# Optimization experiments

Hardware: AMD Instinct MI355X
Metric: run time of the kernel (lower is better)

## Reference

```python
"""Hybrid diffusion / flow-matching backbone over latent tokens with an un-noised context prefix.

Inputs:  x (BATCH, SEQ, D_MODEL) noisy latent tokens on a GRID_W-wide grid (row = t // GRID_W, col = t % GRID_W),
         c (BATCH, D_MODEL) per-sample conditioning, ctx (BATCH, CTX_LEN, D_MODEL) context tokens,
         c_ctx (D_MODEL,) learned context modulation vector, plus all layer weights.
Layers:  even -> bidirectional RG-LRU head group || bidirectional S5 head group (one input / one output projection);
         odd  -> multi-head latent attention (low-rank q / kv, decoupled 2-D axial rotary key).
         Every branch carries a SiLU gate path; adaLN shift/scale/gate per sub-layer; RMSNorm pre-norm.
Output:  (BATCH, SEQ, D_MODEL) final-RMSNormed latent stream.
"""
import math
import jax
import jax.numpy as jnp
from jax import lax

D_MODEL = 1024
BATCH = 8
SEQ = 2048
DEPTH = 4

CTX_LEN = 256
GRID_W = 64
N_EVEN = (DEPTH + 1) // 2
N_ODD = DEPTH // 2
NORM_EPS = 1e-6
F32 = jnp.float32

LRU_WIDTH = D_MODEL
LRU_HEADS = 8
LRU_HEAD_DIM = LRU_WIDTH // LRU_HEADS
LRU_CONV = 4
LRU_C = 8.0

S5_WIDTH = D_MODEL // 2
S5_GROUP = 16
S5_GROUPS = S5_WIDTH // S5_GROUP
S5_STATE = 64
S5_DT_MIN = 1e-3
S5_DT_MAX = 1e-1

EVEN_SPLITS = (LRU_WIDTH, 2 * LRU_WIDTH, 2 * LRU_WIDTH + S5_WIDTH)
EVEN_IN = 2 * LRU_WIDTH + 2 * S5_WIDTH
EVEN_MIX = LRU_WIDTH + S5_WIDTH

MLA_HEADS = 8
MLA_Q_RANK = 384
MLA_KV_RANK = 256
MLA_NOPE = 128
MLA_ROPE = 64
MLA_V = 128
MLA_WIDTH = MLA_HEADS * MLA_V
MLA_SPLITS = (MLA_Q_RANK, MLA_Q_RANK + MLA_KV_RANK, MLA_Q_RANK + MLA_KV_RANK + MLA_ROPE)
MLA_IN = MLA_Q_RANK + MLA_KV_RANK + MLA_ROPE + MLA_WIDTH
MLA_SCALE = 1.0 / math.sqrt(MLA_NOPE + MLA_ROPE)
ROPE_AXIS = MLA_ROPE // 2
ROPE_BASE = 10000.0
Q_BLOCK = 128


def rmsnorm(x, g):
    xf = x.astype(F32)
    y = xf * lax.rsqrt(jnp.mean(xf * xf, axis=-1, keepdims=True) + NORM_EPS)
    return (y * g.astype(F32)).astype(x.dtype)


def modulation(cond, w, b):
    return jnp.split(jax.nn.silu(cond) @ w + b, 3, axis=-1)


def dwconv_centred(u, w, b):
    L = u.shape[1]
    up = jnp.pad(u, ((0, 0), (LRU_CONV // 2, LRU_CONV - 1 - LRU_CONV // 2), (0, 0)))
    out = b
    for k in range(LRU_CONV):
        out = out + up[:, k:k + L] * w[k]
    return out


def _real_combine(e1, e2):
    a1, b1 = e1
    a2, b2 = e2
    return a1 * a2, a2 * b1 + b2


def real_scan(a, b, h0, reverse):
    a_cum, h = lax.associative_scan(_real_combine, (a, b), reverse=reverse, axis=1)
    if h0 is not None:
        h = h + a_cum * h0[:, None]
    return h


def _complex_combine(e1, e2):
    ar1, ai1, br1, bi1 = e1
    ar2, ai2, br2, bi2 = e2
    return (ar1 * ar2 - ai1 * ai2, ar1 * ai2 + ai1 * ar2,
            ar2 * br1 - ai2 * bi1 + br2, ar2 * bi1 + ai2 * br1 + bi2)


def complex_scan(a_re, a_im, b_re, b_im, h0, reverse):
    a_re = jnp.broadcast_to(a_re, b_re.shape)
    a_im = jnp.broadcast_to(a_im, b_re.shape)
    ar, ai, hr, hi = lax.associative_scan(_complex_combine, (a_re, a_im, b_re, b_im), reverse=reverse, axis=1)
    if h0 is not None:
        h0r, h0i = h0[0][:, None], h0[1][:, None]
        hr, hi = hr + ar * h0r - ai * h0i, hi + ar * h0i + ai * h0r
    return hr, hi


def rglru_coeffs(u, wr, br, wi, bi, lam):
    uh = u.reshape(*u.shape[:-1], LRU_HEADS, LRU_HEAD_DIM)
    r = jax.nn.sigmoid(jnp.einsum('blhi,hij->blhj', uh, wr.astype(F32)).reshape(u.shape) + br.astype(F32))
    i = jax.nn.sigmoid(jnp.einsum('blhi,hij->blhj', uh, wi.astype(F32)).reshape(u.shape) + bi.astype(F32))
    log_a = -LRU_C * r * jax.nn.softplus(-lam.astype(F32))
    a = jnp.exp(log_a)
    b = jnp.sqrt(-jnp.expm1(2.0 * log_a)) * (i * u)
    return a, b


def rglru_mix(x_ctx, x_lat, conv_w, conv_b, wr, br, wi, bi, lam, with_ctx):
    u_ctx = dwconv_centred(x_ctx, conv_w, conv_b).astype(F32)
    u_lat = dwconv_centred(x_lat, conv_w, conv_b).astype(F32)
    hs_ctx, hs_lat = [], []
    for d, rev in enumerate((False, True)):
        a_c, b_c = rglru_coeffs(u_ctx, wr[d], br[d], wi[d], bi[d], lam[d])
        h_c = real_scan(a_c, b_c, None, rev)
        h0 = h_c[:, 0] if rev else h_c[:, -1]
        a_l, b_l = rglru_coeffs(u_lat, wr[d], br[d], wi[d], bi[d], lam[d])
        hs_lat.append(real_scan(a_l, b_l, h0, rev))
        hs_ctx.append(h_c)
    y_lat = hs_lat[0] + hs_lat[1]
    y_ctx = hs_ctx[0] + hs_ctx[1] if with_ctx else None
    return y_ctx, y_lat


def s5_discretise(lam_re, lam_im, log_dt, b_re, b_im):
    lam_re = lam_re.astype(F32)
    lam_im = lam_im.astype(F32)
    dt = jnp.exp(log_dt.astype(F32))
    mag = jnp.exp(lam_re * dt)
    ab_re = mag * jnp.cos(lam_im * dt)
    ab_im = mag * jnp.sin(lam_im * dt)
    den = lam_re * lam_re + lam_im * lam_im
    nr = ab_re - 1.0
    f_re = (nr * lam_re + ab_im * lam_im) / den
    f_im = (ab_im * lam_re - nr * lam_im) / den
    b_re = b_re.astype(F32)
    b_im = b_im.astype(F32)
    bb_re = f_re[..., None] * b_re - f_im[..., None] * b_im
    bb_im = f_re[..., None] * b_im + f_im[..., None] * b_re
    return ab_re, ab_im, bb_re, bb_im


def s5_mix(u_ctx, u_lat, lam_re, lam_im, log_dt, b_re, b_im, c_re, c_im, d_skip, glu_w, glu_b, with_ctx):
    dtype = u_lat.dtype
    uc = u_ctx.astype(F32).reshape(*u_ctx.shape[:-1], S5_GROUPS, S5_GROUP)
    ul = u_lat.astype(F32).reshape(*u_lat.shape[:-1], S5_GROUPS, S5_GROUP)
    ys_ctx, ys_lat = [], []
    for d, rev in enumerate((False, True)):
        ab_re, ab_im, bb_re, bb_im = s5_discretise(lam_re[d], lam_im[d], log_dt[d], b_re[d], b_im[d])
        cr, ci = c_re[d].astype(F32), c_im[d].astype(F32)
        hc_re, hc_im = complex_scan(ab_re, ab_im,
                                    jnp.einsum('blgh,gph->blgp', uc, bb_re),
                                    jnp.einsum('blgh,gph->blgp', uc, bb_im), None, rev)
        idx = 0 if rev else -1
        hl_re, hl_im = complex_scan(ab_re, ab_im,
                                    jnp.einsum('blgh,gph->blgp', ul, bb_re),
                                    jnp.einsum('blgh,gph->blgp', ul, bb_im),
                                    (hc_re[:, idx], hc_im[:, idx]), rev)
        ys_lat.append(jnp.einsum('ghp,blgp->blgh', cr, hl_re) - jnp.einsum('ghp,blgp->blgh', ci, hl_im))
        if with_ctx:
            ys_ctx.append(jnp.einsum('ghp,blgp->blgh', cr, hc_re) - jnp.einsum('ghp,blgp->blgh', ci, hc_im))

    def finish(ys, u):
        y = ys[0] + ys[1] + d_skip.astype(F32) * u
        y = jax.nn.gelu(y.reshape(*y.shape[:2], S5_WIDTH)).astype(dtype)
        return y * jax.nn.sigmoid(y @ glu_w + glu_b)

    y_lat = finish(ys_lat, ul)
    y_ctx = finish(ys_ctx, uc) if with_ctx else None
    return y_ctx, y_lat


def even_mix(h_ctx, h_lat, w_in, conv_w, conv_b, wr, br, wi, bi, lam, lam_re, lam_im, log_dt,
             b_re, b_im, c_re, c_im, d_skip, glu_w, glu_b, w_out, with_ctx):
    xa_c, ga_c, ub_c, gb_c = jnp.split(h_ctx @ w_in, EVEN_SPLITS, axis=-1)
    xa_l, ga_l, ub_l, gb_l = jnp.split(h_lat @ w_in, EVEN_SPLITS, axis=-1)
    ya_c, ya_l = rglru_mix(xa_c, xa_l, conv_w, conv_b, wr, br, wi, bi, lam, with_ctx)
    yb_c, yb_l = s5_mix(ub_c, ub_l, lam_re, lam_im, log_dt, b_re, b_im, c_re, c_im, d_skip, glu_w, glu_b, with_ctx)

    def merge(ya, ga, yb, gb):
        return jnp.concatenate([ya.astype(ga.dtype) * jax.nn.silu(ga), yb * jax.nn.silu(gb)], axis=-1) @ w_out

    out_lat = merge(ya_l, ga_l, yb_l, gb_l)
    out_ctx = merge(ya_c, ga_c, yb_c, gb_c) if with_ctx else None
    return out_ctx, out_lat


def axial_rope(n_tokens):
    rows = n_tokens // GRID_W
    row = jnp.repeat(jnp.arange(rows, dtype=F32), GRID_W)
    col = jnp.tile(jnp.arange(GRID_W, dtype=F32), rows)
    inv = ROPE_BASE ** (-jnp.arange(0, ROPE_AXIS, 2, dtype=F32) / ROPE_AXIS)
    ang = jnp.concatenate([row[:, None] * inv, col[:, None] * inv], axis=-1)
    return jnp.cos(ang), jnp.sin(ang)


def apply_rope(x, cos, sin):
    x1, x2 = jnp.split(x.astype(F32), 2, axis=-1)
    return jnp.concatenate([x1 * cos - x2 * sin, x2 * cos + x1 * sin], axis=-1).astype(x.dtype)


def attend(qn, qr, kn, kr, v):
    s = jnp.einsum('bqhd,bkhd->bhqk', qn, kn) + jnp.einsum('bqhr,bkr->bhqk', qr, kr)
    p = jax.nn.softmax(s.astype(F32) * MLA_SCALE, axis=-1)
    return jnp.einsum('bhqk,bkhd->bqhd', p.astype(v.dtype), v)


def mla_mix(h_ctx, h_lat, w_in, q_norm, w_uq, kv_norm, w_ukv, w_out, with_ctx):
    def project(h):
        cq, ckv, kr, gate = jnp.split(h @ w_in, MLA_SPLITS, axis=-1)
        q = (rmsnorm(cq, q_norm) @ w_uq).reshape(*h.shape[:2], MLA_HEADS, MLA_NOPE + MLA_ROPE)
        kv = (rmsnorm(ckv, kv_norm) @ w_ukv).reshape(*h.shape[:2], MLA_HEADS, MLA_NOPE + MLA_V)
        return q[..., :MLA_NOPE], q[..., MLA_NOPE:], kv[..., :MLA_NOPE], kr, kv[..., MLA_NOPE:], gate

    qn_c, qr_c, kn_c, kr_c, v_c, g_c = project(h_ctx)
    qn_l, qr_l, kn_l, kr_l, v_l, g_l = project(h_lat)
    bsz, n_lat = h_lat.shape[0], h_lat.shape[1]
    cos, sin = axial_rope(n_lat)
    qr_l = apply_rope(qr_l, cos[:, None], sin[:, None])
    kr_l = apply_rope(kr_l, cos, sin)
    kn = jnp.concatenate([kn_c, kn_l], axis=1)
    kr = jnp.concatenate([kr_c, kr_l], axis=1)
    v = jnp.concatenate([v_c, v_l], axis=1)
    nb = n_lat // Q_BLOCK
    qn_b = qn_l.reshape(bsz, nb, Q_BLOCK, MLA_HEADS, MLA_NOPE).swapaxes(0, 1)
    qr_b = qr_l.reshape(bsz, nb, Q_BLOCK, MLA_HEADS, MLA_ROPE).swapaxes(0, 1)
    o_l = lax.map(lambda qs: attend(qs[0], qs[1], kn, kr, v), (qn_b, qr_b))
    o_l = o_l.swapaxes(0, 1).reshape(bsz, n_lat, MLA_WIDTH)
    out_lat = (o_l * jax.nn.silu(g_l)) @ w_out
    out_ctx = None
    if with_ctx:
        o_c = attend(qn_c, qr_c, kn_c, kr_c, v_c).reshape(bsz, h_ctx.shape[1], MLA_WIDTH)
        out_ctx = (o_c * jax.nn.silu(g_c)) @ w_out
    return out_ctx, out_lat


def setup_inputs(seed: int = 0) -> dict:
    key = jax.random.key(seed)
    ks = iter(jax.random.split(key, 48))

    def nrm(shape, scale):
        return jax.random.normal(next(ks), shape, F32) * scale

    def gain(shape):
        return 1.0 + nrm(shape, 0.05)

    D = D_MODEL
    G, P, H = S5_GROUPS, S5_STATE, S5_GROUP
    v = jax.random.uniform(next(ks), (N_EVEN, 2, LRU_WIDTH), F32, minval=0.9, maxval=0.999)
    a0 = v ** (1.0 / LRU_C)
    lru_lam = jnp.log(a0) - jnp.log1p(-a0)
    s5_log_dt = jax.random.uniform(next(ks), (N_EVEN, 2, G, P), F32,
                                   minval=math.log(S5_DT_MIN), maxval=math.log(S5_DT_MAX))
    return {
        'x': nrm((BATCH, SEQ, D), 1.0),
        'c': nrm((BATCH, D), 1.0),
        'ctx': nrm((BATCH, CTX_LEN, D), 1.0),
        'c_ctx': nrm((D,), 1.0),
        'norm_g': gain((DEPTH, D)),
        'mod_w': nrm((DEPTH, D, 3 * D), 0.5 * D ** -0.5),
        'mod_b': nrm((DEPTH, 3 * D), 0.01),
        'ev_w_in': nrm((N_EVEN, D, EVEN_IN), D ** -0.5),
        'lru_conv_w': nrm((N_EVEN, LRU_CONV, LRU_WIDTH), LRU_CONV ** -0.5),
        'lru_conv_b': nrm((N_EVEN, LRU_WIDTH), 0.01),
        'lru_wr': nrm((N_EVEN, 2, LRU_HEADS, LRU_HEAD_DIM, LRU_HEAD_DIM), LRU_HEAD_DIM ** -0.5),
        'lru_br': nrm((N_EVEN, 2, LRU_WIDTH), 0.01),
        'lru_wi': nrm((N_EVEN, 2, LRU_HEADS, LRU_HEAD_DIM, LRU_HEAD_DIM), LRU_HEAD_DIM ** -0.5),
        'lru_bi': nrm((N_EVEN, 2, LRU_WIDTH), 0.01),
        'lru_lam': lru_lam,
        's5_lam_re': -0.5 * jnp.exp(nrm((N_EVEN, 2, G, P), 0.05)),
        's5_lam_im': jnp.pi * jnp.arange(P, dtype=F32) + nrm((N_EVEN, 2, G, P), 0.01),
        's5_log_dt': s5_log_dt,
        's5_b_re': nrm((N_EVEN, 2, G, P, H), (2.0 * H) ** -0.5),
        's5_b_im': nrm((N_EVEN, 2, G, P, H), (2.0 * H) ** -0.5),
        's5_c_re': nrm((N_EVEN, 2, G, H, P), P ** -0.5),
        's5_c_im': nrm((N_EVEN, 2, G, H, P), P ** -0.5),
        's5_d': nrm((N_EVEN, G, H), 1.0),
        's5_glu_w': nrm((N_EVEN, S5_WIDTH, S5_WIDTH), S5_WIDTH ** -0.5),
        's5_glu_b': nrm((N_EVEN, S5_WIDTH), 0.01),
        'ev_w_out': nrm((N_EVEN, EVEN_MIX, D), EVEN_MIX ** -0.5),
        'mla_w_in': nrm((N_ODD, D, MLA_IN), D ** -0.5),
        'mla_q_norm': gain((N_ODD, MLA_Q_RANK)),
        'mla_w_uq': nrm((N_ODD, MLA_Q_RANK, MLA_HEADS * (MLA_NOPE + MLA_ROPE)), MLA_Q_RANK ** -0.5),
        'mla_kv_norm': gain((N_ODD, MLA_KV_RANK)),
        'mla_w_ukv': nrm((N_ODD, MLA_KV_RANK, MLA_HEADS * (MLA_NOPE + MLA_V)), MLA_KV_RANK ** -0.5),
        'mla_w_out': nrm((N_ODD, MLA_WIDTH, D), MLA_WIDTH ** -0.5),
        'final_g': gain((D,)),
    }


def reference(x, c, ctx, c_ctx, norm_g, mod_w, mod_b,
              ev_w_in, lru_conv_w, lru_conv_b, lru_wr, lru_br, lru_wi, lru_bi, lru_lam,
              s5_lam_re, s5_lam_im, s5_log_dt, s5_b_re, s5_b_im, s5_c_re, s5_c_im, s5_d,
              s5_glu_w, s5_glu_b, ev_w_out,
              mla_w_in, mla_q_norm, mla_w_uq, mla_kv_norm, mla_w_ukv, mla_w_out,
              final_g):
    ctx_s = ctx
    for l in range(DEPTH):
        with_ctx = l < DEPTH - 1
        sh_l, sc_l, gt_l = modulation(c, mod_w[l], mod_b[l])
        sh_c, sc_c, gt_c = modulation(c_ctx, mod_w[l], mod_b[l])
        n_lat = rmsnorm(x, norm_g[l]) * (1.0 + sc_l[:, None]) + sh_l[:, None]
        n_ctx = rmsnorm(ctx_s, norm_g[l]) * (1.0 + sc_c) + sh_c
        if l % 2 == 0:
            e = l // 2
            o_ctx, o_lat = even_mix(n_ctx, n_lat, ev_w_in[e], lru_conv_w[e], lru_conv_b[e],
                                    lru_wr[e], lru_br[e], lru_wi[e], lru_bi[e], lru_lam[e],
                                    s5_lam_re[e], s5_lam_im[e], s5_log_dt[e], s5_b_re[e], s5_b_im[e],
                                    s5_c_re[e], s5_c_im[e], s5_d[e], s5_glu_w[e], s5_glu_b[e],
                                    ev_w_out[e], with_ctx)
        else:
            o = l // 2
            o_ctx, o_lat = mla_mix(n_ctx, n_lat, mla_w_in[o], mla_q_norm[o], mla_w_uq[o],
                                   mla_kv_norm[o], mla_w_ukv[o], mla_w_out[o], with_ctx)
        x = x + gt_l[:, None] * o_lat
        if with_ctx:
            ctx_s = ctx_s + gt_c * o_ctx
    return rmsnorm(x, final_g)
```

## Files before the change

kernel.hip:

```cpp
#include <hip/hip_runtime.h>
#include <hip/hip_cooperative_groups.h>
#include <cstdio>
#include <cstdint>
#include <cmath>

typedef unsigned short bf16_t;
typedef short bf16x8 __attribute__((ext_vector_type(8)));
typedef float f32x4 __attribute__((ext_vector_type(4)));
typedef unsigned u32x2 __attribute__((ext_vector_type(2)));

constexpr int D = 1024, NB = 8, SEQ = 2048, CTX = 256, SALL = 2304, NTOK = NB * SALL;
constexpr int DEPTH = 4;
constexpr int EVEN_IN = 3072, EVEN_MIX = 1536, S5W = 512, S5G = 32, S5P = 64, S5H = 16;
constexpr int MLA_IN = 1728, QR = 384, KVR = 256, ROPE = 64, NOPE = 128, VD = 128, HEADS = 8, QW = 1536, KVW = 2048;

constexpr size_t OFF_WBF  = 0;
constexpr size_t SZ_WBF   = 40u << 20;
constexpr size_t OFF_MOD  = OFF_WBF + SZ_WBF;
constexpr size_t SZ_MOD   = 4 * 9 * 3072 * 4;
constexpr size_t OFF_MISC = OFF_MOD + ((SZ_MOD + 255) / 256) * 256;
constexpr size_t SZ_MISC  = 256 << 10;
constexpr size_t OFF_CTXS = OFF_MISC + SZ_MISC;
constexpr size_t SZ_CTXS  = (size_t)NB * CTX * D * 4;
constexpr size_t OFF_TAB  = OFF_CTXS + SZ_CTXS;
constexpr size_t SZ_TAB   = 18u << 20;
constexpr size_t OFF_ACT  = OFF_TAB + SZ_TAB;
constexpr size_t SZ_N   = (size_t)NTOK * D * 2;
constexpr size_t E_N    = OFF_ACT;
constexpr size_t E_UB   = E_N + SZ_N;
constexpr size_t E_MRG  = E_UB + (size_t)NTOK * 512 * 2;
constexpr size_t E_F    = E_MRG + (size_t)NTOK * 1536 * 2;
constexpr size_t E_YB   = E_F + (size_t)NTOK * 512 * 2;
constexpr size_t E_END  = E_YB + (size_t)NTOK * 512 * 2;
constexpr size_t O_KV   = OFF_ACT;
constexpr size_t O_N    = OFF_ACT;
constexpr size_t O_CQ   = O_KV + (size_t)NTOK * KVW * 2;
constexpr size_t O_CKV  = O_CQ + (size_t)NTOK * QR * 2;
constexpr size_t O_KR   = O_CKV + (size_t)NTOK * KVR * 2;
constexpr size_t O_MSG  = O_KR + (size_t)NTOK * ROPE * 2;
constexpr size_t O_SSP  = O_MSG + (size_t)NTOK * D * 2;
constexpr size_t O_END  = O_SSP + (size_t)NTOK * 16 * 4;
constexpr size_t OFF_SSX = O_END > E_END ? O_END : E_END;
constexpr size_t OFF_X16 = OFF_SSX + (size_t)NTOK * 16 * 4;
constexpr size_t WS_NEED = OFF_X16 + (size_t)8 * 2048 * 1024 * 2;

constexpr size_t WE_SZ = 3145728 + 1572864 + 262144 + 524288, WO_SZ = 1835008 + 589824 + 524288 + 1048576;
constexpr size_t WE_IN = 0, WE_OUT = 3145728, WE_GLU = WE_OUT + 1572864, WE_LRU = WE_GLU + 262144;
constexpr size_t WO_BASE = 2 * WE_SZ, WO_IN = 0, WO_UQ = 1835008, WO_UKV = WO_UQ + 589824, WO_OUT = WO_UKV + 524288;
constexpr size_t OFF_SHW = OFF_WBF + (2 * WE_SZ + 2 * WO_SZ) * 2;
constexpr size_t OFF_GM = OFF_SHW + 4 * 9 * 3072 * 4;
static_assert(OFF_GM + 4 * 9 * 1024 * 4 <= SZ_WBF, "weights");
constexpr size_t OFF_ROPE = OFF_MISC;
constexpr size_t OFF_BAR  = OFF_MISC + 16384;

struct Params {
    const float* in[33];
    float* xout;
    char* ws;
};

__device__ __forceinline__ bf16_t f2bf(float f) { unsigned u = __float_as_uint(f); u += 0x7fffu + ((u >> 16) & 1u); return (bf16_t)(u >> 16); }
__device__ __forceinline__ float bf2f(bf16_t h) { return __uint_as_float((unsigned)h << 16); }
__device__ __forceinline__ float silu_f(float x) { return x / (1.f + expf(-x)); }
__device__ __forceinline__ float sigmoid_f(float x) { return 1.f / (1.f + expf(-x)); }
__device__ __forceinline__ float gelu_tanh(float x) { return 0.5f * x * (1.f + tanhf(0.7978845608028654f * (x + 0.044715f * x * x * x))); }
__device__ __forceinline__ int row_cond(int r) { int b = r / SALL; int s = r - b * SALL; return s < CTX ? 8 : b; }
__device__ __forceinline__ bf16_t* resid_row(const Params& p, int r) {
    int b = r / SALL, s = r - b * SALL;
    return s < CTX ? (bf16_t*)(p.ws + OFF_CTXS) + (size_t)(b * CTX + s) * D : (bf16_t*)(p.ws + OFF_X16) + (size_t)(b * SEQ + (s - CTX)) * D;
}

constexpr int NTHR = 512;
constexpr int SMEM_BYTES = 163840;

__device__ __forceinline__ unsigned cvtpk(float lo, float hi);
__device__ __forceinline__ unsigned pack2bf(float a, float b) { return (unsigned)f2bf(a) | ((unsigned)f2bf(b) << 16); }
__device__ __forceinline__ void st_bf4(bf16_t* p, f32x4 v) { u32x2 w; w.x = pack2bf(v[0], v[1]); w.y = pack2bf(v[2], v[3]); *(u32x2*)p = w; }
__device__ __forceinline__ f32x4 ld_bf4(const bf16_t* p) { u32x2 w = *(const u32x2*)p; f32x4 v; v[0] = __uint_as_float(w.x << 16); v[1] = __uint_as_float(w.x & 0xffff0000u); v[2] = __uint_as_float(w.y << 16); v[3] = __uint_as_float(w.y & 0xffff0000u); return v; }

typedef unsigned u32x4v __attribute__((ext_vector_type(4)));
__device__ __forceinline__ void st_bf8(bf16_t* p, f32x4 a, f32x4 b) { u32x4v w; w.x = cvtpk(a[0], a[1]); w.y = cvtpk(a[2], a[3]); w.z = cvtpk(b[0], b[1]); w.w = cvtpk(b[2], b[3]); *(u32x4v*)p = w; }
__device__ __forceinline__ void ld_bf8(const bf16_t* p, f32x4& a, f32x4& b) { u32x4v w = *(const u32x4v*)p;
    a[0] = __uint_as_float(w.x << 16); a[1] = __uint_as_float(w.x & 0xffff0000u); a[2] = __uint_as_float(w.y << 16); a[3] = __uint_as_float(w.y & 0xffff0000u);
    b[0] = __uint_as_float(w.z << 16); b[1] = __uint_as_float(w.z & 0xffff0000u); b[2] = __uint_as_float(w.w << 16); b[3] = __uint_as_float(w.w & 0xffff0000u); }
__device__ __forceinline__ float sigmoid_fast(float x) { return __builtin_amdgcn_rcpf(1.f + __builtin_amdgcn_exp2f(-1.4426950408889634f * x)); }
__device__ __forceinline__ float silu_fast(float x) { return x * sigmoid_fast(x); }

struct WDesc { const float* src; const float* kscale; bf16_t* dst; int K, N, Npad, ldw; float scale; };
__device__ __forceinline__ WDesc get_wdesc(const Params& p, int id) {
    bf16_t* wb = (bf16_t*)(p.ws + OFF_WBF); WDesc d; d.kscale = nullptr; d.scale = 1.f;
    if (id < 70) { int e = id / 35, j = id % 35; bf16_t* base = wb + e * WE_SZ;
        if (j == 0) { d.src = p.in[7] + (size_t)e * 1024 * 3072; d.K = 1024; d.N = 3072; d.Npad = 3072; d.ldw = 3072; d.dst = base + WE_IN; }
        else if (j == 1) { d.src = p.in[25] + (size_t)e * 1536 * 1024; d.K = 1536; d.N = 1024; d.Npad = 1024; d.ldw = 1024; d.dst = base + WE_OUT; }
        else if (j == 2) { d.src = p.in[23] + (size_t)e * 512 * 512; d.K = 512; d.N = 512; d.Npad = 512; d.ldw = 512; d.dst = base + WE_GLU; }
        else { int q = j - 3; int h = q & 7, gate = (q >> 3) & 1, dd = q >> 4;
            d.src = p.in[gate ? 12 : 10] + ((size_t)((e * 2 + dd) * 8 + h)) * 16384; d.K = 128; d.N = 128; d.Npad = 128; d.ldw = 128; d.scale = -1.4426950408889634f;
            d.dst = base + WE_LRU + (size_t)h * 512 * 128 + (size_t)((dd * 2 + gate) * 128) * 128; }
    } else { int o = (id - 70) / 4, j = (id - 70) % 4; bf16_t* base = wb + WO_BASE + o * WO_SZ;
        if (j == 0) { d.src = p.in[26] + (size_t)o * 1024 * 1728; d.K = 1024; d.N = 1728; d.Npad = 1792; d.ldw = 1728; d.dst = base + WO_IN; }
        else if (j == 1) { d.src = p.in[28] + (size_t)o * 384 * 1536; d.K = 384; d.N = 1536; d.Npad = 1536; d.ldw = 1536; d.dst = base + WO_UQ; d.kscale = p.in[27] + o * 384; }
        else if (j == 2) { d.src = p.in[30] + (size_t)o * 256 * 2048; d.K = 256; d.N = 2048; d.Npad = 2048; d.ldw = 2048; d.dst = base + WO_UKV; d.kscale = p.in[29] + o * 256; }
        else { d.src = p.in[31] + (size_t)o * 1024 * 1024; d.K = 1024; d.N = 1024; d.Npad = 1024; d.ldw = 1024; d.dst = base + WO_OUT; }
    }
    return d;
}
constexpr int N_WDESC = 78;
__device__ void phase_prep_weights(const Params& p, char* smem) {
    float* tile = (float*)smem;
    int tid_ = threadIdx.x; asm volatile("" : "+v"(tid_)); const int tid = tid_;
    const int kk0 = tid >> 4, c4 = (tid & 15) * 4;
    int id = 0, base = 0; WDesc d = get_wdesc(p, 0); int tk = d.K / 64, nt = tk * (d.Npad / 64);
    int t = blockIdx.x;
    auto seek = [&](int tt) { while (id < N_WDESC && tt >= base + nt) { base += nt; ++id; if (id < N_WDESC) { d = get_wdesc(p, id); tk = d.K / 64; nt = tk * (d.Npad / 64); } } };
    auto ldtile = [&](const WDesc& dd, int k0, int n0, f32x4& v0, f32x4& v1) {
        const int n = n0 + c4; const bool in = n < dd.N;
        v0 = in ? *(const f32x4*)(dd.src + (size_t)(k0 + kk0) * dd.ldw + n) : (f32x4){0.f, 0.f, 0.f, 0.f};
        v1 = in ? *(const f32x4*)(dd.src + (size_t)(k0 + kk0 + 32) * dd.ldw + n) : (f32x4){0.f, 0.f, 0.f, 0.f}; };
    seek(t);
    f32x4 a0, a1; WDesc dc = d; int k0c = 0, n0c = 0; bool have = id < N_WDESC;
    if (have) { int lt = t - base; k0c = (lt % tk) * 64; n0c = (lt / tk) * 64; ldtile(dc, k0c, n0c, a0, a1); }
    while (have) {
        const int tn = t + gridDim.x; seek(tn);
        f32x4 b0 = {0.f, 0.f, 0.f, 0.f}, b1 = {0.f, 0.f, 0.f, 0.f}; WDesc dn = d; int k0n = 0, n0n = 0; const bool haven = id < N_WDESC;
        if (haven) { int lt = tn - base; k0n = (lt % tk) * 64; n0n = (lt / tk) * 64; ldtile(dn, k0n, n0n, b0, b1); }
        const float s0 = (dc.kscale ? dc.kscale[k0c + kk0] * dc.scale : dc.scale), s1 = (dc.kscale ? dc.kscale[k0c + kk0 + 32] * dc.scale : dc.scale);
        __syncthreads();
#pragma unroll
        for (int j = 0; j < 4; ++j) { tile[kk0 * 65 + c4 + j] = a0[j] * s0; tile[(kk0 + 32) * 65 + c4 + j] = a1[j] * s1; }
        __syncthreads();
        { int n = tid >> 3, k8 = (tid & 7) * 8; unsigned w[4];
#pragma unroll
          for (int j = 0; j < 4; ++j) w[j] = cvtpk(tile[(k8 + 2 * j) * 65 + n], tile[(k8 + 2 * j + 1) * 65 + n]);
          uint4 o; o.x = w[0]; o.y = w[1]; o.z = w[2]; o.w = w[3];
          *(uint4*)(dc.dst + (size_t)(n0c + n) * dc.K + k0c + k8) = o; }
        t = tn; have = haven; dc = dn; k0c = k0n; n0c = n0n; a0 = b0; a1 = b1;
    }
    if (blockIdx.x == 0) { float2* tab = (float2*)(p.ws + OFF_ROPE);
        for (int i = tid; i < 1024; i += NTHR) { int pos = i >> 4, f = i & 15; float inv = powf(10000.f, -(float)(2 * f) / 32.f); float ang = (float)pos * inv; tab[i] = make_float2(cosf(ang), sinf(ang)); } }
}

template <int MF> __device__ __forceinline__ void rope_rotate(f32x4 (&acc)[MF][4], int row0, int fr, int fq, const float2* tab) {
#pragma unroll
    for (int m = 0; m < MF; ++m) { int r = row0 + m * 16 + fr; int s = r % SALL; int t = s - CTX; if (t < 0) t = 0;
        const int pos = fq < 2 ? (t >> 6) : (t & 63);
#pragma unroll
        for (int tt = 0; tt < 2; ++tt) {
#pragma unroll
            for (int j = 0; j < 4; ++j) { float2 cs = tab[pos * 16 + ((8 * fq + 4 * tt + j) & 15)]; float a = acc[m][tt][j], b = acc[m][tt + 2][j];
                if (s >= CTX) { acc[m][tt][j] = a * cs.x - b * cs.y; acc[m][tt + 2][j] = b * cs.x + a * cs.y; } } } }
}
template <int MF, int NG, class Epi, int AMODE = 0>
__device__ void gemm_phase(const bf16_t* __restrict__ A, int lda, const bf16_t* __restrict__ Bt, int ldb, int M, int N, int K, const Epi& epi, char* smem, const float2* rope_tab) {
    constexpr int BM = 64 * MF, A_BYTES = BM * 128, B_BYTES = 128 * 128, STAGE = A_BYTES + B_BYTES;
    static_assert(3 * STAGE <= SMEM_BYTES - 16, "gemm lds");
    int tid_ = threadIdx.x; asm volatile("" : "+v"(tid_)); const int tid = tid_, wid = tid >> 6, lane = tid & 63, wm = wid >> 1, wn = wid & 1, fr = lane & 15, fq = lane >> 4;
    const int nM = M / BM, nN = N / 128, nk = K / 64;
    const int xcd = blockIdx.x & 7, jw = blockIdx.x >> 3, nj = gridDim.x >> 3;
    constexpr int MGC = 8 / NG; const int ng = xcd % NG, mg = xcd / NG, gn = nN / NG;
    const int npx = (nM - mg + MGC - 1) / MGC;
    const int ldr = tid >> 3, ldc = ((tid & 7) ^ (ldr & 7)) << 3;
    const int ldrB = (ldr & ~31) | (8 * ((ldr & 15) >> 2) + 4 * ((ldr & 31) >> 4) + (ldr & 3));
#define GEMM_AROW(pmx, pnx, i_) (AMODE == 0 ? A + (size_t)((pmx) * BM + (i_) * 64 + ldr) * lda + ldc \
        : A + ((size_t)(((pmx) * BM + (i_) * 64 + ldr) / 72) * SALL + (((pmx) * BM + (i_) * 64 + ldr) % 72) * 32 + (ldc >> 4)) * 512 + ((pnx) >> 1) * 16 + (ldc & 15))
#define GEMM_STAGE(buf, k0) do { char* As_ = smem + (buf) * STAGE; char* Bs_ = As_ + A_BYTES; \
        _Pragma("unroll") for (int i_ = 0; i_ < MF; ++i_) __builtin_amdgcn_global_load_lds((const unsigned*)(Ag[i_] + (AMODE == 0 ? (k0) : (k0) * 32)), (__attribute__((address_space(3))) unsigned*)(As_ + tid * 16 + i_ * 8192), 16, 0, 0); \
        _Pragma("unroll") for (int i_ = 0; i_ < 2; ++i_) __builtin_amdgcn_global_load_lds((const unsigned*)(Bg + (size_t)(i_ * 64) * ldb + (k0)), (__attribute__((address_space(3))) unsigned*)(Bs_ + tid * 16 + i_ * 8192), 16, 0, 0); } while (0)
#define GEMM_LOADF(AF, WF, bufi, ks) do { const char* As_ = smem + (bufi) * STAGE; const char* Bs_ = As_ + A_BYTES; \
        _Pragma("unroll") for (int n_ = 0; n_ < 4; ++n_) { int row_ = wn * 64 + n_ * 16 + fr; WF[n_] = *(const bf16x8*)(Bs_ + row_ * 128 + ((((ks) * 4 + fq) ^ (row_ & 7)) << 4)); } \
        _Pragma("unroll") for (int m_ = 0; m_ < MF; ++m_) { int row_ = wm * (16 * MF) + m_ * 16 + fr; AF[m_] = *(const bf16x8*)(As_ + row_ * 128 + ((((ks) * 4 + fq) ^ (row_ & 7)) << 4)); } } while (0)
#define SBAR() __builtin_amdgcn_sched_barrier(0)
#define GEMM_STAGE_A(buf, k0) do { char* As_ = smem + (buf) * STAGE; \
        _Pragma("unroll") for (int i_ = 0; i_ < MF; ++i_) __builtin_amdgcn_global_load_lds((const unsigned*)(Ag[i_] + (AMODE == 0 ? (k0) : (k0) * 32)), (__attribute__((address_space(3))) unsigned*)(As_ + tid * 16 + i_ * 8192), 16, 0, 0); } while (0)
#define GEMM_STAGE_B(buf, k0) do { char* Bs_ = smem + (buf) * STAGE + A_BYTES; \
        _Pragma("unroll") for (int i_ = 0; i_ < 2; ++i_) __builtin_amdgcn_global_load_lds((const unsigned*)(Bg + (size_t)(i_ * 64) * ldb + (k0)), (__attribute__((address_space(3))) unsigned*)(Bs_ + tid * 16 + i_ * 8192), 16, 0, 0); } while (0)
#define GEMM_LOADW(WF, bufi, ks) do { const char* Bs_ = smem + (bufi) * STAGE + A_BYTES; \
        _Pragma("unroll") for (int n_ = 0; n_ < 4; ++n_) { int row_ = wn * 64 + n_ * 16 + fr; WF[n_] = *(const bf16x8*)(Bs_ + row_ * 128 + ((((ks) * 4 + fq) ^ (row_ & 7)) << 4)); } } while (0)
#define GEMM_LOADA(AF, bufi, ks) do { const char* As_ = smem + (bufi) * STAGE; \
        _Pragma("unroll") for (int m_ = 0; m_ < MF; ++m_) { int row_ = wm * (16 * MF) + m_ * 16 + fr; AF[m_] = *(const bf16x8*)(As_ + row_ * 128 + ((((ks) * 4 + fq) ^ (row_ & 7)) << 4)); } } while (0)
#define GEMM_MMA_ROW(m_, AF, WF) do { _Pragma("unroll") for (int n_ = 0; n_ < 4; ++n_) acc[m_][n_] = __builtin_amdgcn_mfma_f32_16x16x32_bf16(WF[n_], AF[m_], acc[m_][n_], 0, 0, 0); } while (0)
#define GEMM_MMA(AF, WF) do { __builtin_amdgcn_s_setprio(1); \
        _Pragma("unroll") for (int m_ = 0; m_ < MF; ++m_) _Pragma("unroll") for (int n_ = 0; n_ < 4; ++n_) acc[m_][n_] = __builtin_amdgcn_mfma_f32_16x16x32_bf16(WF[n_], AF[m_], acc[m_][n_], 0, 0, 0); \
        __builtin_amdgcn_s_setprio(0); } while (0)
#define GEMM_TILE(itx, PM, PN) do { PM = mg + MGC * ((itx) / gn); PN = ng * gn + (itx) % gn; } while (0)
    const int nitems = npx * gn;
    int it = jw;
    if (it < nitems) {
        int pm, pn; GEMM_TILE(it, pm, pn);
        const bf16_t* Ag[MF];
#pragma unroll
        for (int i = 0; i < MF; ++i) Ag[i] = GEMM_AROW(pm, pn, i);
        const bf16_t* Bg = Bt + (size_t)(pn * 128 + ldrB) * ldb + ldc;
        __syncthreads();
        GEMM_STAGE(0, 0); if (nk > 1) GEMM_STAGE(1, 64);
    }
    for (; it < nitems; it += nj) {
        int pm, pn; GEMM_TILE(it, pm, pn);
        const int brow = pm * BM, bcol = pn * 128;
        f32x4 acc[MF][4];
#pragma unroll
        for (int m = 0; m < MF; ++m)
#pragma unroll
            for (int n = 0; n < 4; ++n) acc[m][n] = (f32x4){0.f, 0.f, 0.f, 0.f};
        const bf16_t* Ag[MF];
#pragma unroll
        for (int i = 0; i < MF; ++i) Ag[i] = GEMM_AROW(pm, pn, i);
        const bf16_t* Bg = Bt + (size_t)(bcol + ldrB) * ldb + ldc;
        asm volatile("s_waitcnt vmcnt(0)" ::: "memory");
        asm volatile("" ::: "memory"); __builtin_amdgcn_s_barrier(); asm volatile("" ::: "memory");
        bf16x8 a0[MF], w0[4], a1[MF], w1[4];
        GEMM_LOADF(a0, w0, 0, 0);
        __builtin_amdgcn_s_waitcnt(0xC07F);
        int buf = 0;
        for (int kt = 0; kt < nk; ++kt) {
            const bool more = kt + 2 < nk; int nb2 = buf + 2; if (nb2 >= 3) nb2 -= 3;
            SBAR(); GEMM_MMA_ROW(0, a0, w0); SBAR(); GEMM_LOADW(w1, buf, 1); SBAR();
            if (MF > 1) { GEMM_MMA_ROW(1, a0, w0); SBAR(); }
            GEMM_LOADA(a1, buf, 1); SBAR();
            if (more) GEMM_STAGE_A(nb2, (kt + 2) * 64);
            SBAR();
            if (MF > 2) { GEMM_MMA_ROW(2, a0, w0); SBAR(); }
            if (more) GEMM_STAGE_B(nb2, (kt + 2) * 64);
            SBAR();
            if (MF > 3) { GEMM_MMA_ROW(3, a0, w0); SBAR(); }
            if (kt + 1 < nk) {
                if (more) { if (MF == 4) asm volatile("s_waitcnt vmcnt(6)" ::: "memory"); else if (MF == 3) asm volatile("s_waitcnt vmcnt(5)" ::: "memory"); else asm volatile("s_waitcnt vmcnt(4)" ::: "memory"); }
                else asm volatile("s_waitcnt vmcnt(0)" ::: "memory");
            }
            __builtin_amdgcn_s_waitcnt(0xC07F);
            asm volatile("" ::: "memory"); __builtin_amdgcn_s_barrier(); asm volatile("" ::: "memory");
            int nb = buf + 1; if (nb >= 3) nb -= 3;
            const bool nxt = kt + 1 < nk;
            SBAR(); GEMM_MMA_ROW(0, a1, w1); SBAR(); if (nxt) GEMM_LOADW(w0, nb, 0); SBAR();
            if (MF > 1) { GEMM_MMA_ROW(1, a1, w1); SBAR(); }
            if (nxt) GEMM_LOADA(a0, nb, 0);
            SBAR();
            if (MF > 2) { GEMM_MMA_ROW(2, a1, w1); SBAR(); }
            if (MF > 3) { GEMM_MMA_ROW(3, a1, w1); SBAR(); }
            __builtin_amdgcn_s_waitcnt(0xC07F);
            buf = nb;
        }
        float rstd_m[MF]; f32x4 shw_n[4];
        if constexpr (Epi::HAS_PRE) {
            float* rs = (float*)(smem + 2 * STAGE);
            if (tid < 2 * BM) { const int rr = tid >> 1; const f32x4* s = (const f32x4*)(epi.SSX + (size_t)(brow + rr) * 16 + (tid & 1) * 8); const f32x4 a = s[0], b = s[1];
                float t = (a[0] + a[1]) + (a[2] + a[3]) + (b[0] + b[1]) + (b[2] + b[3]); t += __shfl_xor(t, 1);
                if ((tid & 1) == 0) rs[rr] = 1.0f / sqrtf(t * (1.f / 1024.f) + 1e-6f); }
            __syncthreads();
#pragma unroll
            for (int m = 0; m < MF; ++m) rstd_m[m] = rs[wm * (16 * MF) + m * 16 + fr];
            const float* shw = epi.shw_l + row_cond(brow) * 3072 + (bcol + wn * 64) + 8 * fq;
#pragma unroll
            for (int n = 0; n < 4; ++n) shw_n[n] = *(const f32x4*)(shw + 32 * (n >> 1) + 4 * (n & 1));
            __builtin_amdgcn_s_waitcnt(0xC07F);
            asm volatile("s_waitcnt vmcnt(0)" ::: "memory");
        }
        if (it + nj < nitems) { int pm2, pn2; GEMM_TILE(it + nj, pm2, pn2);
            const bf16_t* Bg2 = Bt + (size_t)(pn2 * 128 + ldrB) * ldb + ldc;
            { const bf16_t* Ag[MF];
#pragma unroll
              for (int i = 0; i < MF; ++i) Ag[i] = GEMM_AROW(pm2, pn2, i);
              const bf16_t* Bg = Bg2; GEMM_STAGE(0, 0); if (nk > 1) GEMM_STAGE(1, 64); } }
        const int row0 = brow + wm * (16 * MF), col0 = bcol + wn * 64;
        if constexpr (Epi::HAS_PRE) {
#pragma unroll
            for (int m = 0; m < MF; ++m)
#pragma unroll
                for (int n = 0; n < 4; ++n)
#pragma unroll
                    for (int j = 0; j < 4; ++j) acc[m][n][j] = acc[m][n][j] * rstd_m[m] + shw_n[n][j]; }
        if (Epi::HAS_ROWSS) { if (epi.rowss_block(col0)) {
#pragma unroll
            for (int m = 0; m < MF; ++m) { float s = 0.f;
#pragma unroll
                for (int n = 0; n < 4; ++n)
#pragma unroll
                    for (int j = 0; j < 4; ++j) s += acc[m][n][j] * acc[m][n][j];
                s += __shfl_xor(s, 16); s += __shfl_xor(s, 32);
                if (fq == 0) epi.rowss(row0 + m * 16 + fr, col0, s); } } }
        if (Epi::HAS_ROPE) { if (epi.rope_block(col0)) rope_rotate<MF>(acc, row0, fr, fq, rope_tab); }
        if constexpr (Epi::HAS_PRELOAD) {
            typename Epi::PL pl[MF][2];
#pragma unroll
            for (int m = 0; m < MF; ++m) { const int row = row0 + m * 16 + fr; const auto rc = epi.row_ctx(row);
#pragma unroll
                for (int g = 0; g < 2; ++g) pl[m][g] = epi.preload(rc, row, col0 + 32 * g + 8 * fq); }
#pragma unroll
            for (int m = 0; m < MF; ++m) { const int row = row0 + m * 16 + fr; const auto rc = epi.row_ctx(row); float ssq = 0.f;
#pragma unroll
                for (int g = 0; g < 2; ++g) ssq += epi.vec8p(rc, row, col0 + 32 * g + 8 * fq, acc[m][2 * g], acc[m][2 * g + 1], pl[m][g]);
                if (Epi::HAS_ROWSS_POST) { ssq += __shfl_xor(ssq, 16); ssq += __shfl_xor(ssq, 32); if (fq == 0) epi.rowss_post(row, col0, ssq); } }
        } else {
#pragma unroll
        for (int m = 0; m < MF; ++m) { const int row = row0 + m * 16 + fr; const auto rc = epi.row_ctx(row);
#pragma unroll
            for (int g = 0; g < 2; ++g) epi.vec8(rc, row, col0 + 32 * g + 8 * fq, acc[m][2 * g], acc[m][2 * g + 1]); }
        }
    }
#undef GEMM_AROW
#undef GEMM_STAGE
#undef GEMM_LOADF
#undef GEMM_MMA
#undef GEMM_STAGE_A
#undef GEMM_STAGE_B
#undef GEMM_LOADW
#undef GEMM_LOADA
#undef GEMM_MMA_ROW
#undef GEMM_TILE
}

struct NoCtx {};
struct PreCtx { float rstd; const float* shw; };
__device__ __forceinline__ PreCtx pre_ctx(const float* SSX, const float* shw_l, int r) { const f32x4* s = (const f32x4*)(SSX + (size_t)r * 16); f32x4 a = s[0], b = s[1], c = s[2], d = s[3];
    float t = (a[0] + a[1]) + (a[2] + a[3]) + (b[0] + b[1]) + (b[2] + b[3]) + (c[0] + c[1]) + (c[2] + c[3]) + (d[0] + d[1]) + (d[2] + d[3]);
    return PreCtx{1.0f / sqrtf(t * (1.f / 1024.f) + 1e-6f), shw_l + row_cond(r) * 3072}; }
struct VEpiEvenIn { static constexpr bool HAS_PRE = true; static constexpr bool HAS_PRELOAD = false; struct PL {}; static constexpr bool HAS_ROPE = false, HAS_ROWSS = false; bf16_t* XA; bf16_t* UB; bf16_t* MRG; const float* SSX; const float* shw_l;
    __device__ __forceinline__ bool rope_block(int) const { return false; }
    __device__ __forceinline__ bool rowss_block(int) const { return false; }
    __device__ __forceinline__ void rowss(int, int, float) const {}
    __device__ __forceinline__ NoCtx row_ctx(int) const { return NoCtx{}; }
    __device__ __forceinline__ void vec8(const NoCtx&, int r, int c, f32x4 lo, f32x4 hi) const {
        if (c < 1024) st_bf8(XA + (size_t)r * 1024 + c, lo, hi);
        else if (c < 2048) { for (int j = 0; j < 4; ++j) { lo[j] = silu_fast(lo[j]); hi[j] = silu_fast(hi[j]); } st_bf8(MRG + (size_t)r * 1536 + (c - 1024), lo, hi); }
        else if (c < 2560) st_bf8(UB + (size_t)r * 512 + (c - 2048), lo, hi);
        else { for (int j = 0; j < 4; ++j) { lo[j] = silu_fast(lo[j]); hi[j] = silu_fast(hi[j]); } st_bf8(MRG + (size_t)r * 1536 + 1024 + (c - 2560), lo, hi); }
    } };
struct VEpiGlu { static constexpr bool HAS_ROWSS_POST = false; __device__ __forceinline__ void rowss_post(int, int, float) const {} static constexpr bool HAS_PRE = false; static constexpr bool HAS_PRELOAD = true; struct PL { f32x4 y0, y1, g0, g1; }; static constexpr bool HAS_ROPE = false, HAS_ROWSS = false; const bf16_t* YB; bf16_t* MRG; const float* bias;
    __device__ __forceinline__ bool rope_block(int) const { return false; }
    __device__ __forceinline__ bool rowss_block(int) const { return false; }
    __device__ __forceinline__ void rowss(int, int, float) const {}
    __device__ __forceinline__ NoCtx row_ctx(int) const { return NoCtx{}; }
    __device__ __forceinline__ PL preload(const NoCtx&, int r, int c) const { PL q; ld_bf8(YB + (size_t)r * 512 + c, q.y0, q.y1); ld_bf8(MRG + (size_t)r * 1536 + 1024 + c, q.g0, q.g1); return q; }
    __device__ __forceinline__ float vec8p(const NoCtx&, int r, int c, f32x4 lo, f32x4 hi, const PL& q) const {
        f32x4 b0 = *(const f32x4*)(bias + c), b1 = *(const f32x4*)(bias + c + 4);
        for (int j = 0; j < 4; ++j) { lo[j] = q.y0[j] * sigmoid_fast(lo[j] + b0[j]) * q.g0[j]; hi[j] = q.y1[j] * sigmoid_fast(hi[j] + b1[j]) * q.g1[j]; }
        st_bf8(MRG + (size_t)r * 1536 + 1024 + c, lo, hi); return 0.f;
    } };
struct VEpiS5F { static constexpr bool HAS_PRE = false; static constexpr bool HAS_PRELOAD = false; struct PL {}; static constexpr bool HAS_ROPE = false, HAS_ROWSS = false; float* F;
    __device__ __forceinline__ bool rope_block(int) const { return false; }
    __device__ __forceinline__ bool rowss_block(int) const { return false; }
    __device__ __forceinline__ void rowss(int, int, float) const {}
    __device__ __forceinline__ NoCtx row_ctx(int) const { return NoCtx{}; }
    __device__ __forceinline__ void vec8(const NoCtx&, int r, int c, f32x4 lo, f32x4 hi) const { float* f = F + ((size_t)r * 32 + (c >> 8)) * 256 + (c & 255); *(f32x4*)f = lo; *(f32x4*)(f + 4) = hi; } };
struct ResidCtx { bf16_t* x; const float* g; const float* gm; };
struct VEpiResid { static constexpr bool HAS_ROWSS_POST = true; static constexpr bool HAS_PRE = false; static constexpr bool HAS_PRELOAD = true; struct PL { u32x4v xv; }; static constexpr bool HAS_ROPE = false, HAS_ROWSS = false;
    Params p; const float* mod; const float* gm_next; bf16_t* An; float* SSX;
    __device__ __forceinline__ bool rope_block(int) const { return false; }
    __device__ __forceinline__ bool rowss_block(int) const { return false; }
    __device__ __forceinline__ void rowss(int, int, float) const {}
    __device__ __forceinline__ void rowss_post(int r, int c0, float s) const { if (gm_next) SSX[(size_t)r * 16 + (c0 >> 6)] = s; }
    __device__ __forceinline__ ResidCtx row_ctx(int r) const { const int cd = row_cond(r); return ResidCtx{resid_row(p, r), mod + cd * 3072 + 2048, gm_next ? gm_next + cd * 1024 : nullptr}; }
    __device__ __forceinline__ PL preload(const ResidCtx& rc, int r, int c) const { PL q; q.xv = *(const u32x4v*)(rc.x + c); return q; }
    __device__ __forceinline__ float vec8p(const ResidCtx& rc, int r, int c, f32x4 lo, f32x4 hi, const PL& q) const {
        bf16_t* x = rc.x + c; f32x4 x0, x1; x0[0] = __uint_as_float(q.xv.x << 16); x0[1] = __uint_as_float(q.xv.x & 0xffff0000u); x0[2] = __uint_as_float(q.xv.y << 16); x0[3] = __uint_as_float(q.xv.y & 0xffff0000u);
        x1[0] = __uint_as_float(q.xv.z << 16); x1[1] = __uint_as_float(q.xv.z & 0xffff0000u); x1[2] = __uint_as_float(q.xv.w << 16); x1[3] = __uint_as_float(q.xv.w & 0xffff0000u); f32x4 g0 = *(const f32x4*)(rc.g + c), g1 = *(const f32x4*)(rc.g + c + 4);
        for (int j = 0; j < 4; ++j) { x0[j] += g0[j] * lo[j]; x1[j] += g1[j] * hi[j]; }
        st_bf8(x, x0, x1);
        float ss = 0.f;
        if (rc.gm) { f32x4 m0 = *(const f32x4*)(rc.gm + c), m1 = *(const f32x4*)(rc.gm + c + 4); f32x4 a0, a1;
            for (int j = 0; j < 4; ++j) { ss += x0[j] * x0[j] + x1[j] * x1[j]; a0[j] = x0[j] * m0[j]; a1[j] = x1[j] * m1[j]; }
            st_bf8(An + (size_t)r * 1024 + c, a0, a1); }
        return ss;
    } };
struct VEpiMlaIn { static constexpr bool HAS_PRE = true; static constexpr bool HAS_PRELOAD = false; struct PL {}; static constexpr bool HAS_ROPE = true, HAS_ROWSS = true; bf16_t* CQ; bf16_t* CKV; bf16_t* KR; bf16_t* MSG; float* SSP; const float* SSX; const float* shw_l;
    __device__ __forceinline__ bool rope_block(int c0) const { return c0 == 640; }
    __device__ __forceinline__ bool rowss_block(int c0) const { return c0 < 640; }
    __device__ __forceinline__ void rowss(int r, int c0, float s) const { SSP[(size_t)r * 16 + (c0 >> 6)] = s; }
    __device__ __forceinline__ NoCtx row_ctx(int) const { return NoCtx{}; }
    __device__ __forceinline__ void vec8(const NoCtx&, int r, int c, f32x4 lo, f32x4 hi) const {
        if (c < 384) st_bf8(CQ + (size_t)r * 384 + c, lo, hi);
        else if (c < 640) st_bf8(CKV + (size_t)r * 256 + (c - 384), lo, hi);
        else if (c < 704) st_bf8(KR + (size_t)r * 64 + (c - 640), lo, hi);
        else if (c < 1728) { for (int j = 0; j < 4; ++j) { lo[j] = silu_fast(lo[j]); hi[j] = silu_fast(hi[j]); } st_bf8(MSG + (size_t)r * 1024 + (c - 704), lo, hi); }
    } };
struct VEpiRowScale { static constexpr bool HAS_PRE = false; static constexpr bool HAS_PRELOAD = false; struct PL {}; static constexpr bool HAS_ROPE = true, HAS_ROWSS = false; bf16_t* O; int ldo; const float* SSP; int t0, nt; float invk; int rope_mod;
    __device__ __forceinline__ bool rope_block(int c0) const { return rope_mod != 0 && (c0 % 192) == 128; }
    __device__ __forceinline__ bool rowss_block(int) const { return false; }
    __device__ __forceinline__ void rowss(int, int, float) const {}
    __device__ __forceinline__ float row_ctx(int r) const { float s = 0.f; for (int t = 0; t < nt; ++t) s += SSP[(size_t)r * 16 + t0 + t]; return 1.0f / sqrtf(s * invk + 1e-6f); }
    __device__ __forceinline__ void vec8(const float& rstd, int r, int c, f32x4 lo, f32x4 hi) const { for (int j = 0; j < 4; ++j) { lo[j] *= rstd; hi[j] *= rstd; } st_bf8(O + (size_t)r * ldo + c, lo, hi); } };

typedef short s16x4 __attribute__((ext_vector_type(4)));
typedef float f32x16 __attribute__((ext_vector_type(16)));
typedef unsigned u32x4 __attribute__((ext_vector_type(4)));
constexpr float ATT_SCALE = 0.07216878364870322f;
constexpr float ATT_THR = 8.f;
constexpr int SHM_V = 64 * 128 * 2, SHM_K = 64 * 128 * 2, SHM_R = 64 * 64 * 2;
#define KSWZ(row, colB) ((row) * 256 + ((colB) ^ (((row) & 15) << 4)))
#define RSWZF(row) ((((row) >> 1) & 3) | ((((row) >> 4) & 1) << 2))
#define RSWZ(row, colB) ((row) * 128 + ((colB) ^ (RSWZF(row) << 4)))
__device__ __forceinline__ int crow(int r, int hi) { return (r & 3) + 8 * (r >> 2) + 4 * hi; }
__device__ __forceinline__ unsigned cvtpk(float lo, float hi) { unsigned r; asm volatile("v_cvt_pk_bf16_f32 %0, %1, %2" : "=v"(r) : "v"(lo), "v"(hi)); return r; }
__device__ __forceinline__ void partialSM(f32x16& p0, f32x16& p1, float& m_reg, float& mn, float& alpha) {
    constexpr float C = ATT_SCALE * 1.4426950408889634f;
    float pmax = p0[0];
#pragma unroll
    for (int r = 1; r < 16; ++r) pmax = fmaxf(pmax, p0[r]);
#pragma unroll
    for (int r = 0; r < 16; ++r) pmax = fmaxf(pmax, p1[r]);
    { auto rr = __builtin_amdgcn_permlane32_swap(__float_as_uint(pmax), __float_as_uint(pmax), false, false);
      pmax = fmaxf(__uint_as_float(rr[0]), __uint_as_float(rr[1])); }
    if (__builtin_expect(__all(pmax - m_reg <= ATT_THR / ATT_SCALE), 1)) { mn = m_reg; alpha = 1.f; }
    else { mn = fmaxf(m_reg, pmax); alpha = __builtin_amdgcn_exp2f((m_reg - mn) * C); m_reg = mn; }
    float mnC = -mn * C;
#pragma unroll
    for (int r = 0; r < 16; ++r) p0[r] = fmaf(p0[r], C, mnC);
#pragma unroll
    for (int r = 0; r < 16; ++r) p1[r] = fmaf(p1[r], C, mnC);
#pragma unroll
    for (int r = 0; r < 16; ++r) p0[r] = __builtin_amdgcn_exp2f(p0[r]);
}
__device__ __forceinline__ void finishSM(f32x16& p0, f32x16& p1, float alpha, float& l_reg, bf16x8& pa0, bf16x8& pa1, bf16x8& pa2, bf16x8& pa3) {
#pragma unroll
    for (int r = 0; r < 16; ++r) p1[r] = __builtin_amdgcn_exp2f(p1[r]);
    float ps = 0;
#pragma unroll
    for (int r = 0; r < 16; ++r) ps += p0[r];
#pragma unroll
    for (int r = 0; r < 16; ++r) ps += p1[r];
    { auto rr = __builtin_amdgcn_permlane32_swap(__float_as_uint(ps), __float_as_uint(ps), false, false);
      ps = __uint_as_float(rr[0]) + __uint_as_float(rr[1]); }
    l_reg = l_reg * alpha + ps;
#define PK4(P, BASE, OUT) do { unsigned a0 = cvtpk(P[BASE + 0], P[BASE + 1]), a1 = cvtpk(P[BASE + 2], P[BASE + 3]);   \
    unsigned b0 = cvtpk(P[BASE + 4], P[BASE + 5]), b1 = cvtpk(P[BASE + 6], P[BASE + 7]);                              \
    auto r0 = __builtin_amdgcn_permlane32_swap(a0, b0, false, false); auto r1 = __builtin_amdgcn_permlane32_swap(a1, b1, false, false); \
    u32x4 w = {r0[0], r1[0], r0[1], r1[1]}; OUT = *reinterpret_cast<bf16x8*>(&w); } while (0)
    PK4(p0, 0, pa0); PK4(p0, 8, pa1); PK4(p1, 0, pa2); PK4(p1, 8, pa3);
#undef PK4
}
__device__ __forceinline__ int v_st(int k, int c) { const int kk = (k & ~0xC) | ((k & 4) << 1) | ((k & 8) >> 1); return ((kk >> 3) * 4 + (c >> 5)) * 512 + ((kk & 7) * 32 + (c & 31)) * 2; }
__device__ __forceinline__ int v_rd_base(int lane) { return ((lane & 3) << 3) | (((lane >> 2) & 3) << 6) | (((lane >> 4) & 1) << 5) | (((lane >> 5) & 1) << 8); }
constexpr int v_rd_off(int d0, int ks, int half) { return d0 * 512 + ks * 4096 + half * 2048; }
template <int OFF> __device__ __forceinline__ s16x4 tr_read(int vb) { s16x4 r; asm volatile("ds_read_b64_tr_b16 %0, %1 offset:%2" : "=&v"(r) : "v"(vb), "i"(OFF) : "memory"); return r; }
#define TRV(D0, KS, HF) tr_read<v_rd_off(D0, KS, HF)>(vb)
#define PKV(L, H) (bf16x8){L[0], L[1], L[2], L[3], H[0], H[1], H[2], H[3]}
__device__ __forceinline__ void pv_all(f32x16 (&o)[4], int vb, bf16x8 pa0, bf16x8 pa1, bf16x8 pa2, bf16x8 pa3) {
    s16x4 a0 = TRV(0, 0, 0), a1 = TRV(0, 0, 1), a2 = TRV(0, 1, 0), a3 = TRV(0, 1, 1), a4 = TRV(0, 2, 0), a5 = TRV(0, 2, 1), a6 = TRV(0, 3, 0), a7 = TRV(0, 3, 1);
    s16x4 b0 = TRV(1, 0, 0), b1 = TRV(1, 0, 1), b2 = TRV(1, 1, 0), b3 = TRV(1, 1, 1), b4 = TRV(1, 2, 0), b5 = TRV(1, 2, 1), b6 = TRV(1, 3, 0), b7 = TRV(1, 3, 1);
    asm volatile("s_waitcnt lgkmcnt(8)" ::: "memory"); SBAR();
    o[0] = __builtin_amdgcn_mfma_f32_32x32x16_bf16(pa0, PKV(a0, a1), o[0], 0, 0, 0); o[0] = __builtin_amdgcn_mfma_f32_32x32x16_bf16(pa1, PKV(a2, a3), o[0], 0, 0, 0);
    o[0] = __builtin_amdgcn_mfma_f32_32x32x16_bf16(pa2, PKV(a4, a5), o[0], 0, 0, 0); o[0] = __builtin_amdgcn_mfma_f32_32x32x16_bf16(pa3, PKV(a6, a7), o[0], 0, 0, 0);
    SBAR();
    a0 = TRV(2, 0, 0); a1 = TRV(2, 0, 1); a2 = TRV(2, 1, 0); a3 = TRV(2, 1, 1); a4 = TRV(2, 2, 0); a5 = TRV(2, 2, 1); a6 = TRV(2, 3, 0); a7 = TRV(2, 3, 1);
    asm volatile("s_waitcnt lgkmcnt(8)" ::: "memory"); SBAR();
    o[1] = __builtin_amdgcn_mfma_f32_32x32x16_bf16(pa0, PKV(b0, b1), o[1], 0, 0, 0); o[1] = __builtin_amdgcn_mfma_f32_32x32x16_bf16(pa1, PKV(b2, b3), o[1], 0, 0, 0);
    o[1] = __builtin_amdgcn_mfma_f32_32x32x16_bf16(pa2, PKV(b4, b5), o[1], 0, 0, 0); o[1] = __builtin_amdgcn_mfma_f32_32x32x16_bf16(pa3, PKV(b6, b7), o[1], 0, 0, 0);
    SBAR();
    b0 = TRV(3, 0, 0); b1 = TRV(3, 0, 1); b2 = TRV(3, 1, 0); b3 = TRV(3, 1, 1); b4 = TRV(3, 2, 0); b5 = TRV(3, 2, 1); b6 = TRV(3, 3, 0); b7 = TRV(3, 3, 1);
    asm volatile("s_waitcnt lgkmcnt(8)" ::: "memory"); SBAR();
    o[2] = __builtin_amdgcn_mfma_f32_32x32x16_bf16(pa0, PKV(a0, a1), o[2], 0, 0, 0); o[2] = __builtin_amdgcn_mfma_f32_32x32x16_bf16(pa1, PKV(a2, a3), o[2], 0, 0, 0);
    o[2] = __builtin_amdgcn_mfma_f32_32x32x16_bf16(pa2, PKV(a4, a5), o[2], 0, 0, 0); o[2] = __builtin_amdgcn_mfma_f32_32x32x16_bf16(pa3, PKV(a6, a7), o[2], 0, 0, 0);
    asm volatile("s_waitcnt lgkmcnt(0)" ::: "memory"); SBAR();
    o[3] = __builtin_amdgcn_mfma_f32_32x32x16_bf16(pa0, PKV(b0, b1), o[3], 0, 0, 0); o[3] = __builtin_amdgcn_mfma_f32_32x32x16_bf16(pa1, PKV(b2, b3), o[3], 0, 0, 0);
    o[3] = __builtin_amdgcn_mfma_f32_32x32x16_bf16(pa2, PKV(b4, b5), o[3], 0, 0, 0); o[3] = __builtin_amdgcn_mfma_f32_32x32x16_bf16(pa3, PKV(b6, b7), o[3], 0, 0, 0);
}
#undef TRV
#undef PKV
__device__ void attn_unit(const bf16_t* __restrict__ Qb, const bf16_t* __restrict__ Kn, const bf16_t* __restrict__ Vh, const bf16_t* __restrict__ Kr, bf16_t* Og, int nkeys, char* lds, int dry = 0) {
    int tid_ = threadIdx.x; asm volatile("" : "+v"(tid_)); const int tid = tid_, wid = tid >> 6, lane = tid & 63, r32 = lane & 31, hi = lane >> 5;
    char* V_lds = lds; char* K_lds = lds + 3 * SHM_V; char* R_lds = K_lds + 3 * SHM_K;
    float* wsx = (float*)(R_lds + 3 * SHM_R) + wid * 64; float* li_l = wsx; float* al_l = wsx + 32;
    float m_reg = -1e30f, l_reg = 0.f; f32x16 o[4];
#pragma unroll
    for (int d = 0; d < 4; ++d)
#pragma unroll
        for (int r = 0; r < 16; ++r) o[d][r] = 0.f;
    bf16x8 qr[12];
    { const bf16_t* Qw = Qb + (size_t)(wid * 32 + r32) * QW + hi * 8;
#pragma unroll
      for (int d0 = 0; d0 < 12; ++d0) qr[d0] = *(const bf16x8*)(Qw + d0 * 16); }
    int offK[2], offV[2], offR;
#pragma unroll
    for (int i = 0; i < 2; ++i) { int pc = 2 * wid + i; int row = 4 * pc + (lane >> 4); offK[i] = row * KVW + (((lane & 15) ^ (row & 15)) << 3);
        int L = pc * 1024 + lane * 16; int st = L >> 9, e = (L & 511) >> 1; int kk = (st >> 2) * 8 + (e >> 5), c = (st & 3) * 32 + (e & 31); int k = (kk & ~0xC) | ((kk & 4) << 1) | ((kk & 8) >> 1);
        offV[i] = k * KVW + c; }
    { int row = 8 * wid + (lane >> 3); offR = row * 64 + (((lane & 7) ^ RSWZF(row)) << 3); }
#define AT_ISSUE(t) do { const int b_ = (t) % 3; const size_t kb_ = (size_t)(t) * 64; \
        _Pragma("unroll") for (int i_ = 0; i_ < 2; ++i_) { \
            __builtin_amdgcn_global_load_lds((const unsigned*)(Kn + kb_ * KVW + offK[i_]), (__attribute__((address_space(3))) unsigned*)(K_lds + b_ * SHM_K + (2 * wid + i_) * 1024 + lane * 16), 16, 0, 0); \
            __builtin_amdgcn_global_load_lds((const unsigned*)(Vh + kb_ * KVW + offV[i_]), (__attribute__((address_space(3))) unsigned*)(V_lds + b_ * SHM_V + (2 * wid + i_) * 1024 + lane * 16), 16, 0, 0); } \
        __builtin_amdgcn_global_load_lds((const unsigned*)(Kr + kb_ * 64 + offR), (__attribute__((address_space(3))) unsigned*)(R_lds + b_ * SHM_R + wid * 1024 + lane * 16), 16, 0, 0); } while (0)
#define AT_BAR() do { asm volatile("" ::: "memory"); __builtin_amdgcn_s_barrier(); asm volatile("" ::: "memory"); } while (0)
    const int vb0 = (int)(uintptr_t)V_lds + v_rd_base(lane);
    const int NT = nkeys / 64;
    __syncthreads();
    const int lag = __builtin_amdgcn_readfirstlane(wid >> 2);
    AT_ISSUE(0); AT_ISSUE(1); AT_ISSUE(2);
    asm volatile("s_waitcnt vmcnt(10)" ::: "memory");
    AT_BAR();
    if (lag) AT_BAR();
    int bj = 0;
    for (int j = 0; j < NT; ++j) {
#define AT_TOP_ODD() do { if (j >= 1 && j + 2 < NT) AT_ISSUE(j + 2); } while (0)
#define AT_END_ODD() do { if (j + 1 < NT) { if (j + 2 < NT) asm volatile("s_waitcnt vmcnt(5)" ::: "memory"); else asm volatile("s_waitcnt vmcnt(0)" ::: "memory"); } } while (0)
        if (lag) AT_TOP_ODD();
        f32x16 p0, p1;
#pragma unroll
        for (int r = 0; r < 16; ++r) { p0[r] = 0.f; p1[r] = 0.f; }
        {
          const int kb0 = (int)(uintptr_t)(K_lds + bj * SHM_K) + r32 * 256 + ((hi ^ (r32 & 15)) << 4);
          const int rb0 = (int)(uintptr_t)(R_lds + bj * SHM_R) + r32 * 128 + ((hi ^ RSWZF(r32)) << 4);
#define KRD(dst, addr, OFF) asm volatile("ds_read_b128 %0, %1 offset:%2" : "=v"(dst) : "v"(addr), "i"(OFF) : "memory")
#define KADDR(d0_) ((d0_) < 8 ? (kb0 ^ ((d0_) << 5)) : (rb0 ^ (((d0_) - 8) << 5)))
#define KISSUE(A_, B_, d0_) do { const int ad_ = KADDR(d0_); if ((d0_) < 8) { KRD(A_, ad_, 0); KRD(B_, ad_, 8192); } else { KRD(A_, ad_, 0); KRD(B_, ad_, 4096); } } while (0)
          bf16x8 k0a, k0b, k1a, k1b;
          KISSUE(k0a, k0b, 0); KISSUE(k1a, k1b, 1);
#define QSTEP(A_, B_, d0_) do { \
              if ((d0_) <= 10) asm volatile("s_waitcnt lgkmcnt(2)" ::: "memory"); else asm volatile("s_waitcnt lgkmcnt(0)" ::: "memory"); \
              SBAR(); \
              p0 = __builtin_amdgcn_mfma_f32_32x32x16_bf16(A_, qr[(d0_)], p0, 0, 0, 0); p1 = __builtin_amdgcn_mfma_f32_32x32x16_bf16(B_, qr[(d0_)], p1, 0, 0, 0); \
              SBAR(); \
              if ((d0_) + 2 < 12) KISSUE(A_, B_, (d0_) + 2); } while (0)
          QSTEP(k0a, k0b, 0); QSTEP(k1a, k1b, 1); QSTEP(k0a, k0b, 2); QSTEP(k1a, k1b, 3); QSTEP(k0a, k0b, 4); QSTEP(k1a, k1b, 5);
          QSTEP(k0a, k0b, 6); QSTEP(k1a, k1b, 7); QSTEP(k0a, k0b, 8); QSTEP(k1a, k1b, 9); QSTEP(k0a, k0b, 10); QSTEP(k1a, k1b, 11);
#undef QSTEP
#undef KISSUE
#undef KADDR
#undef KRD
        }
        if (lag) AT_END_ODD();
        AT_BAR();
        if (!lag) AT_TOP_ODD();
        float mn, alpha;
        partialSM(p0, p1, m_reg, mn, alpha);
        if (__any(alpha < 1.f)) { if (hi == 0) al_l[r32] = alpha; asm volatile("s_waitcnt lgkmcnt(0)" ::: "memory");
#pragma unroll
            for (int d = 0; d < 4; ++d)
#pragma unroll
                for (int r = 0; r < 16; ++r) o[d][r] *= al_l[crow(r, hi)]; }
        bf16x8 pa0, pa1, pa2, pa3;
        finishSM(p0, p1, alpha, l_reg, pa0, pa1, pa2, pa3); SBAR();
        pv_all(o, vb0 + bj * SHM_V, pa0, pa1, pa2, pa3);
        if (!lag) AT_END_ODD();
        AT_BAR();
        bj = bj == 2 ? 0 : bj + 1;
    }
    if (!lag) AT_BAR();
#undef AT_TOP_ODD
#undef AT_END_ODD
#undef AT_ISSUE
#undef AT_BAR
    if (hi == 0) li_l[r32] = l_reg; asm volatile("s_waitcnt lgkmcnt(0)" ::: "memory");
    float rli[16];
#pragma unroll
    for (int r = 0; r < 16; ++r) rli[r] = 1.0f / li_l[crow(r, hi)];
    bf16_t* Ow = Og + (size_t)(wid * 32) * 1024;
    bf16_t gt[16][4];
#pragma unroll
    for (int r = 0; r < 16; ++r) { int orow = crow(r, hi);
#pragma unroll
        for (int d0 = 0; d0 < 4; ++d0) gt[r][d0] = __builtin_nontemporal_load(Ow + (size_t)orow * 1024 + d0 * 32 + r32); }
#pragma unroll
    for (int r = 0; r < 16; ++r) { int orow = crow(r, hi);
#pragma unroll
        for (int d0 = 0; d0 < 4; ++d0) { bf16_t* m = Ow + (size_t)orow * 1024 + d0 * 32 + r32; float val = o[d0][r] * rli[r] * bf2f(gt[r][d0]); if (!dry) *m = f2bf(val); else asm volatile("" :: "v"(val)); } }
}
__device__ void phase_attn(const Params& p, bool with_ctx, char* smem, bool dry = false) {
    char* ws = p.ws; const bf16_t* Q = (const bf16_t*)p.xout; const bf16_t* KV = (const bf16_t*)(ws + O_KV); const bf16_t* KR = (const bf16_t*)(ws + O_KR); bf16_t* MSG = (bf16_t*)(ws + O_MSG);
    const int h = blockIdx.x & 7, jw = blockIdx.x >> 3, nj = gridDim.x >> 3;
    const int nunits = 64 + (with_ctx ? 8 : 0);
    for (int lu = jw; lu < nunits; lu += nj) {
        int b, s0, nkeys;
        if (lu < 64) { b = lu >> 3; s0 = CTX + (lu & 7) * 256; nkeys = SALL; } else { b = lu - 64; s0 = 0; nkeys = CTX; }
        size_t rb = (size_t)b * SALL;
        attn_unit(Q + (rb + s0) * QW + h * 192, KV + rb * KVW + h * 256, KV + rb * KVW + h * 256 + 128, KR + rb * 64, MSG + (rb + s0) * 1024 + h * 128, nkeys, smem, dry);
    }
}


__device__ void phase_conv(const Params& p, int e) {
    int tid_ = threadIdx.x; asm volatile("" : "+v"(tid_)); const int tid = tid_;
    const bf16_t* XA = (const bf16_t*)p.xout; bf16_t* U = (bf16_t*)(p.ws + E_N);
    const float* cwp = p.in[8] + (size_t)e * 4 * 1024; const float* cbp = p.in[9] + e * 1024;
    const int gt = blockIdx.x * NTHR + tid, nthreads = gridDim.x * NTHR;
    const int c8 = (gt & 127) * 8; const int nruns = nthreads >> 7; const int rows_per = (NTOK + nruns - 1) / nruns;
    float w[4][8], bias[8];
#pragma unroll
    for (int k = 0; k < 4; ++k) { f32x4 w0 = *(const f32x4*)(cwp + k * 1024 + c8), w1 = *(const f32x4*)(cwp + k * 1024 + c8 + 4);
#pragma unroll
        for (int j = 0; j < 4; ++j) { w[k][j] = w0[j]; w[k][4 + j] = w1[j]; } }
    { f32x4 c0 = *(const f32x4*)(cbp + c8), c1 = *(const f32x4*)(cbp + c8 + 4);
#pragma unroll
      for (int j = 0; j < 4; ++j) { bias[j] = c0[j]; bias[4 + j] = c1[j]; } }
    const int r0 = (gt >> 7) * rows_per; const int r1 = (r0 + rows_per < NTOK) ? r0 + rows_per : NTOK;
    for (int rg = r0; rg < r1; rg += 6) {
        uint4 xv[9];
#pragma unroll
        for (int i = 0; i < 9; ++i) { int rr = rg - 2 + i; rr = rr < 0 ? 0 : (rr >= NTOK ? NTOK - 1 : rr); xv[i] = *(const uint4*)(XA + (size_t)rr * 1024 + c8); }
#pragma unroll
        for (int o6 = 0; o6 < 6; ++o6) { const int r = rg + o6; if (r >= r1) break;
            int b = r / SALL, s = r - b * SALL; int qlo = s < CTX ? 0 : CTX, qhi = s < CTX ? CTX : SALL;
            float acc[8];
#pragma unroll
            for (int j = 0; j < 8; ++j) acc[j] = bias[j];
#pragma unroll
            for (int k = 0; k < 4; ++k) { int s2 = s + k - 2; const uint4 x = xv[o6 + k]; const float m = (s2 >= qlo && s2 < qhi) ? 1.f : 0.f;
                acc[0] += m * w[k][0] * __uint_as_float(x.x << 16); acc[1] += m * w[k][1] * __uint_as_float(x.x & 0xffff0000u); acc[2] += m * w[k][2] * __uint_as_float(x.y << 16); acc[3] += m * w[k][3] * __uint_as_float(x.y & 0xffff0000u);
                acc[4] += m * w[k][4] * __uint_as_float(x.z << 16); acc[5] += m * w[k][5] * __uint_as_float(x.z & 0xffff0000u); acc[6] += m * w[k][6] * __uint_as_float(x.w << 16); acc[7] += m * w[k][7] * __uint_as_float(x.w & 0xffff0000u); }
            uint4 o; o.x = cvtpk(acc[0], acc[1]); o.y = cvtpk(acc[2], acc[3]); o.z = cvtpk(acc[4], acc[5]); o.w = cvtpk(acc[6], acc[7]);
            *(uint4*)(U + (size_t)r * 1024 + c8) = o; } }
}
template <int CTRL> __device__ __forceinline__ float dpp_f(float v, float ident) { return __int_as_float(__builtin_amdgcn_update_dpp(__float_as_int(ident), __float_as_int(v), CTRL, 0xf, 0xf, false)); }
constexpr int LRU_TOK = 128, LRU_D = 2, LRU_R = 3, LRU_SLOT = 49152, LRU_NS = SALL / LRU_TOK;
constexpr int LRU_TOT = LRU_R * LRU_SLOT;
constexpr int LRU_CAR = LRU_TOT + 4 * 8 * 4 * 2 * 8;
static_assert(LRU_CAR + 2 * 4 * 4 * 2 * 4 <= SMEM_BYTES - 16, "lru lds");
__device__ __forceinline__ int lru_chain_s(int d, int i) { return d == 0 ? i : (i < CTX ? CTX - 1 - i : SALL - 1 - (i - CTX)); }
__device__ void lru_item(const Params& p, int e, int b, int h, int q4, char* lds, int dry) {
    int tid_ = threadIdx.x; asm volatile("" : "+v"(tid_)); const int tid = tid_;
    const int wid = __builtin_amdgcn_readfirstlane(tid >> 6), lane = tid & 63, fr = lane & 15, fq = lane >> 4;
    char* ws = p.ws;
    const bf16_t* U = (const bf16_t*)(ws + E_N); bf16_t* HF = (bf16_t*)p.xout; bf16_t* MRG = (bf16_t*)(ws + E_MRG);
    const bf16_t* WL = (const bf16_t*)(ws + OFF_WBF) + e * WE_SZ + WE_LRU + (size_t)h * 512 * 128;
    const size_t rb = (size_t)b * SALL;
    const bool loader = wid >= 4; const int lw = wid & 3, th = wid >> 2;
    const int c8 = q4 * 32 + lw * 8;
    const int che = (fq & 1) * 4 + (fq >> 1) * 2;
    const int chg = h * 128 + c8 + che;
    float2* TOT = (float2*)(lds + LRU_TOT) + lw * 64;
    float* CAR = (float*)(lds + LRU_CAR) + lw * 8;
    for (int d = 0; d < 2; ++d) {
        bf16x8 wfr[4]; f32x4 binit; float sp8[2];
        { int gate = fr >> 3; const bf16_t* wrow = WL + (size_t)((d * 2 + gate) * 128 + c8 + (fr & 7)) * 128 + fq * 8;
#pragma unroll
          for (int ks = 0; ks < 4; ++ks) wfr[ks] = *(const bf16x8*)(wrow + ks * 32);
          const float* bp = p.in[fq < 2 ? 11 : 13] + (e * 2 + d) * 1024 + h * 128 + c8 + (fq & 1) * 4;
#pragma unroll
          for (int j = 0; j < 4; ++j) binit[j] = -1.4426950408889634f * bp[j];
#pragma unroll
          for (int j = 0; j < 2; ++j) { float lam = p.in[14][(e * 2 + d) * 1024 + chg + j]; sp8[j] = -8.f * log1pf(expf(-lam)) * 1.4426950408889634f; } }
        if (fr == 15) { CAR[fq * 2] = 0.f; CAR[fq * 2 + 1] = 0.f; }
#define LRU_ISSUE(s_) do { char* slot_ = lds + ((s_) % LRU_R) * LRU_SLOT; \
            _Pragma("unroll") for (int i_ = 0; i_ < 4; ++i_) { int trow_ = 16 * wid + 4 * i_ + (lane >> 4); size_t grow_ = rb + lru_chain_s(d, (s_) * LRU_TOK + trow_); \
                __builtin_amdgcn_global_load_lds((const unsigned*)(U + grow_ * 1024 + h * 128 + (((lane & 15) ^ (trow_ & 15)) << 3)), (__attribute__((address_space(3))) unsigned*)(slot_ + (4 * wid + i_) * 1024 + lane * 16), 16, 0, 0); } \
            if (d == 1) { size_t gr2_ = rb + lru_chain_s(d, (s_) * LRU_TOK + 16 * wid + (lane >> 2)); \
                __builtin_amdgcn_global_load_lds((const unsigned*)(HF + gr2_ * 1024 + h * 128 + q4 * 32 + (lane & 3) * 8), (__attribute__((address_space(3))) unsigned*)(slot_ + 32768 + wid * 1024 + lane * 16), 16, 0, 16); \
                __builtin_amdgcn_global_load_lds((const unsigned*)(MRG + gr2_ * 1536 + h * 128 + q4 * 32 + (lane & 3) * 8), (__attribute__((address_space(3))) unsigned*)(slot_ + 40960 + wid * 1024 + lane * 16), 16, 0, 0); } } while (0)
#define LRU_WAIT() do { if (d == 1) asm volatile("s_waitcnt vmcnt(6)" ::: "memory"); else asm volatile("s_waitcnt vmcnt(4)" ::: "memory"); } while (0)
        { for (int s = 0; s < LRU_D; ++s) LRU_ISSUE(s); LRU_WAIT(); }
        asm volatile("" ::: "memory"); __builtin_amdgcn_s_barrier(); asm volatile("" ::: "memory");
        for (int k = 0; k < LRU_NS; ++k) {
            if (k + LRU_D < LRU_NS && dry != 2) LRU_ISSUE(k + LRU_D);
            const char* slot = lds + (k % LRU_R) * LRU_SLOT;
            float av[4][2], bv[4][2]; unsigned hfv[4], gv[4];
            if (dry >= 10) {
#pragma unroll
                for (int mi = 0; mi < 4; ++mi) { av[mi][0] = 0.5f; av[mi][1] = 0.5f; bv[mi][0] = 1.f; bv[mi][1] = 1.f; hfv[mi] = 0u; gv[mi] = 0u; } }
            else {
#pragma unroll
            for (int mi = 0; mi < 4; ++mi) { const int mf = 4 * th + mi; const char* rowp = slot + (16 * mf + fr) * 256;
                bf16x8 af0 = *(const bf16x8*)(rowp + (((0 + fq) ^ fr) << 4)), af1 = *(const bf16x8*)(rowp + (((4 + fq) ^ fr) << 4));
                bf16x8 af2 = *(const bf16x8*)(rowp + (((8 + fq) ^ fr) << 4)), af3 = *(const bf16x8*)(rowp + (((12 + fq) ^ fr) << 4));
                const unsigned cu2 = *(const unsigned*)(rowp + (((c8 >> 3) ^ fr) << 4) + che * 2);
                hfv[mi] = 0u; gv[mi] = 0u;
                if (d == 1) { hfv[mi] = *(const unsigned*)(slot + 32768 + (16 * mf + fr) * 64 + (lw * 8 + che) * 2); gv[mi] = *(const unsigned*)(slot + 40960 + (16 * mf + fr) * 64 + (lw * 8 + che) * 2); }
                f32x4 acc = binit;
                acc = __builtin_amdgcn_mfma_f32_16x16x32_bf16(wfr[0], af0, acc, 0, 0, 0);
                acc = __builtin_amdgcn_mfma_f32_16x16x32_bf16(wfr[1], af1, acc, 0, 0, 0);
                acc = __builtin_amdgcn_mfma_f32_16x16x32_bf16(wfr[2], af2, acc, 0, 0, 0);
                acc = __builtin_amdgcn_mfma_f32_16x16x32_bf16(wfr[3], af3, acc, 0, 0, 0);
                auto s0 = __builtin_amdgcn_permlane32_swap(__float_as_uint(acc[0]), __float_as_uint(acc[2]), false, false);
                auto s1 = __builtin_amdgcn_permlane32_swap(__float_as_uint(acc[1]), __float_as_uint(acc[3]), false, false);
                float zr0 = __uint_as_float(s0[0]), zi0 = __uint_as_float(s0[1]), zr1 = __uint_as_float(s1[0]), zi1 = __uint_as_float(s1[1]);
                float r0 = __builtin_amdgcn_rcpf(1.f + __builtin_amdgcn_exp2f(zr0)), i0 = __builtin_amdgcn_rcpf(1.f + __builtin_amdgcn_exp2f(zi0));
                float r1 = __builtin_amdgcn_rcpf(1.f + __builtin_amdgcn_exp2f(zr1)), i1 = __builtin_amdgcn_rcpf(1.f + __builtin_amdgcn_exp2f(zi1));
                float a0 = __builtin_amdgcn_exp2f(r0 * sp8[0]), a1 = __builtin_amdgcn_exp2f(r1 * sp8[1]);
                av[mi][0] = a0; av[mi][1] = a1;
                bv[mi][0] = __builtin_amdgcn_sqrtf(fmaf(-a0, a0, 1.f)) * (i0 * __uint_as_float(cu2 << 16));
                bv[mi][1] = __builtin_amdgcn_sqrtf(fmaf(-a1, a1, 1.f)) * (i1 * __uint_as_float(cu2 & 0xffff0000u)); }
#define LRU_SCAN(N) asm volatile("s_nop 1\n\t" \
                "v_fmac_f32_dpp %0, %0, %8 row_shr:" #N " row_mask:0xf bank_mask:0xf\n\tv_fmac_f32_dpp %1, %1, %9 row_shr:" #N " row_mask:0xf bank_mask:0xf\n\t" \
                "v_fmac_f32_dpp %2, %2, %10 row_shr:" #N " row_mask:0xf bank_mask:0xf\n\tv_fmac_f32_dpp %3, %3, %11 row_shr:" #N " row_mask:0xf bank_mask:0xf\n\t" \
                "v_fmac_f32_dpp %4, %4, %12 row_shr:" #N " row_mask:0xf bank_mask:0xf\n\tv_fmac_f32_dpp %5, %5, %13 row_shr:" #N " row_mask:0xf bank_mask:0xf\n\t" \
                "v_fmac_f32_dpp %6, %6, %14 row_shr:" #N " row_mask:0xf bank_mask:0xf\n\tv_fmac_f32_dpp %7, %7, %15 row_shr:" #N " row_mask:0xf bank_mask:0xf\n\t" \
                "v_mul_f32_dpp %8, %8, %8 row_shr:" #N " row_mask:0xf bank_mask:0xf\n\tv_mul_f32_dpp %9, %9, %9 row_shr:" #N " row_mask:0xf bank_mask:0xf\n\t" \
                "v_mul_f32_dpp %10, %10, %10 row_shr:" #N " row_mask:0xf bank_mask:0xf\n\tv_mul_f32_dpp %11, %11, %11 row_shr:" #N " row_mask:0xf bank_mask:0xf\n\t" \
                "v_mul_f32_dpp %12, %12, %12 row_shr:" #N " row_mask:0xf bank_mask:0xf\n\tv_mul_f32_dpp %13, %13, %13 row_shr:" #N " row_mask:0xf bank_mask:0xf\n\t" \
                "v_mul_f32_dpp %14, %14, %14 row_shr:" #N " row_mask:0xf bank_mask:0xf\n\tv_mul_f32_dpp %15, %15, %15 row_shr:" #N " row_mask:0xf bank_mask:0xf\n\ts_nop 1" \
                : "+v"(bv[0][0]), "+v"(bv[0][1]), "+v"(bv[1][0]), "+v"(bv[1][1]), "+v"(bv[2][0]), "+v"(bv[2][1]), "+v"(bv[3][0]), "+v"(bv[3][1]), \
                  "+v"(av[0][0]), "+v"(av[0][1]), "+v"(av[1][0]), "+v"(av[1][1]), "+v"(av[2][0]), "+v"(av[2][1]), "+v"(av[3][0]), "+v"(av[3][1]))
            LRU_SCAN(1); LRU_SCAN(2); LRU_SCAN(4); LRU_SCAN(8);
            }
#undef LRU_SCAN
            if (fr == 15 && dry != 11) {
#pragma unroll
                for (int mi = 0; mi < 4; ++mi) { TOT[((4 * th + mi) * 4 + fq) * 2 + 0] = make_float2(av[mi][0], bv[mi][0]); TOT[((4 * th + mi) * 4 + fq) * 2 + 1] = make_float2(av[mi][1], bv[mi][1]); } }
            if (k + LRU_D < LRU_NS) LRU_WAIT(); else asm volatile("s_waitcnt vmcnt(0)" ::: "memory");
            asm volatile("s_waitcnt lgkmcnt(0)" ::: "memory");
            asm volatile("" ::: "memory"); __builtin_amdgcn_s_barrier(); asm volatile("" ::: "memory");
            float hin0 = CAR[(k & 1) * 32 + fq * 2], hin1 = CAR[(k & 1) * 32 + fq * 2 + 1];
            for (int sg = 0; sg < 4 * th; ++sg) { float2 t0 = TOT[(sg * 4 + fq) * 2], t1 = TOT[(sg * 4 + fq) * 2 + 1]; hin0 = fmaf(t0.x, hin0, t0.y); hin1 = fmaf(t1.x, hin1, t1.y); }
            const size_t crow0 = rb + lru_chain_s(d, k * LRU_TOK + 64 * th + fr); const long dstep = (d == 0 ? 16 : -16);
#pragma unroll
            for (int mi = 0; mi < 4; ++mi) {
                float h0 = fmaf(av[mi][0], hin0, bv[mi][0]), h1 = fmaf(av[mi][1], hin1, bv[mi][1]);
                { float2 t0 = TOT[((4 * th + mi) * 4 + fq) * 2], t1 = TOT[((4 * th + mi) * 4 + fq) * 2 + 1]; hin0 = fmaf(t0.x, hin0, t0.y); hin1 = fmaf(t1.x, hin1, t1.y); }
                const size_t crow = crow0 + mi * dstep;
                if (d == 0) { if (dry != 4 && dry != 11) *(unsigned*)(HF + crow * 1024 + chg) = cvtpk(h0, h1); else asm volatile("" :: "v"(h0), "v"(h1)); }
                else { float y0 = (h0 + __uint_as_float(hfv[mi] << 16)) * __uint_as_float(gv[mi] << 16), y1 = (h1 + __uint_as_float(hfv[mi] & 0xffff0000u)) * __uint_as_float(gv[mi] & 0xffff0000u);
                    if (dry == 0) *(unsigned*)(MRG + crow * 1536 + chg) = cvtpk(y0, y1); else asm volatile("" :: "v"(y0), "v"(y1)); } }
            if (th == 1 && fr == 15) { CAR[((k + 1) & 1) * 32 + fq * 2] = hin0; CAR[((k + 1) & 1) * 32 + fq * 2 + 1] = hin1; }
            asm volatile("s_waitcnt lgkmcnt(0)" ::: "memory");
            asm volatile("" ::: "memory"); __builtin_amdgcn_s_barrier(); asm volatile("" ::: "memory");
        }
#undef LRU_ISSUE
#undef LRU_WAIT
        asm volatile("s_waitcnt vmcnt(0)" ::: "memory");
        asm volatile("" ::: "memory"); __builtin_amdgcn_s_barrier(); asm volatile("" ::: "memory");
    }
}
__device__ void phase_lru(const Params& p, int e, char* smem, int dry = 0) {
    __syncthreads();
    const int xcd = blockIdx.x & 7, j = blockIdx.x >> 3, nj = gridDim.x >> 3;
    for (int q = j; q < 32; q += nj) { int pair = xcd * 8 + (q >> 2); lru_item(p, e, pair >> 3, pair & 7, q & 3, smem, dry); }
}

constexpr size_t T_MM = 0, T_NM = 8388608, T_KS = 16777216, T_AP = T_KS + 1032192;
static_assert(T_AP + 32768 <= SZ_TAB, "tab");
__device__ void phase_s5_tables(const Params& p, int e, char* smem) {
    int tid_ = threadIdx.x; asm volatile("" : "+v"(tid_)); const int tid = tid_;
    float2* pw = (float2*)smem;
    float2* bb = pw + 33 * 64;
    float2* cc = bb + 64 * 16;
    float* k0 = (float*)(cc + 16 * 64);
    bf16_t* MM = (bf16_t*)(p.ws + OFF_TAB + T_MM); bf16_t* NM = (bf16_t*)(p.ws + OFF_TAB + T_NM); bf16_t* KS = (bf16_t*)(p.ws + OFF_TAB + T_KS); float2* AP = (float2*)(p.ws + OFF_TAB + T_AP);
    for (int it = blockIdx.x; it < 32 * 8; it += gridDim.x) { const int g = it >> 3, part = it & 7;
        for (int d = 0; d < 2; ++d) {
            __syncthreads();
            if (tid < 64) { int pp = tid; size_t gp = ((size_t)(e * 2 + d) * 32 + g) * 64 + pp;
                float lre = p.in[15][gp], lim = p.in[16][gp], dt = expf(p.in[17][gp]);
                float mag = expf(lre * dt), are = mag * cosf(lim * dt), aim = mag * sinf(lim * dt);
                float den = lre * lre + lim * lim, nr = are - 1.f;
                float fre = (nr * lre + aim * lim) / den, fim = (aim * lre - nr * lim) / den;
                for (int hh = 0; hh < 16; ++hh) { float br = p.in[18][gp * 16 + hh], bi = p.in[19][gp * 16 + hh]; bb[pp * 16 + hh] = make_float2(fre * br - fim * bi, fre * bi + fim * br); }
                double ar = are, ai = aim, pr = 1.0, pi = 0.0;
                for (int n = 0; n <= 32; ++n) { pw[n * 64 + pp] = make_float2((float)pr, (float)pi); double t = pr * ar - pi * ai; pi = pr * ai + pi * ar; pr = t; }
                if (part == 0) AP[(g * 2 + d) * 64 + pp] = pw[32 * 64 + pp]; }
            for (int i = tid; i < 1024; i += NTHR) { size_t ci = (((size_t)(e * 2 + d) * 32 + g) * 16) * 64 + i; cc[i] = make_float2(p.in[20][ci], p.in[21][ci]); }
            __syncthreads();
            bf16_t* mm = MM + (size_t)(g * 2 + d) * 128 * 512;
            for (int i = part * 8192 + tid; i < part * 8192 + 8192; i += NTHR) { int n = i >> 9, k = i & 511, pp = n & 63, im = n >> 6, tau = k >> 4, hh = k & 15;
                float2 w = d == 0 ? pw[(31 - tau) * 64 + pp] : pw[tau * 64 + pp]; float2 b2 = bb[pp * 16 + hh];
                float v = im ? (w.x * b2.y + w.y * b2.x) : (w.x * b2.x - w.y * b2.y); mm[i] = f2bf(v); }
            for (int i = part * 8192 + tid; i < part * 8192 + 8192; i += NTHR) { int n = i >> 7, kk = i & 127, tau = n >> 4, hh = n & 15, pp = kk & 63, im = kk >> 6;
                float2 w = d == 0 ? pw[(tau + 1) * 64 + pp] : pw[(32 - tau) * 64 + pp]; float2 c2 = cc[hh * 64 + pp];
                float zr = c2.x * w.x - c2.y * w.y, zi = c2.x * w.y + c2.y * w.x; NM[((size_t)g * 512 + n) * 256 + d * 128 + kk] = f2bf(im ? -zi : zr); }
            for (int i = part * 1024 + tid; i < part * 1024 + 1024; i += NTHR) { int lag = i >> 8, ho = (i >> 4) & 15, hi_ = i & 15; float s = 0.f;
                for (int pp = 0; pp < 64; ++pp) { float2 c2 = cc[ho * 64 + pp], w = pw[lag * 64 + pp], b2 = bb[pp * 16 + hi_]; float zr = c2.x * w.x - c2.y * w.y, zi = c2.x * w.y + c2.y * w.x; s += zr * b2.x - zi * b2.y; }
                if (lag == 0) { if (d == 0) k0[i] = s + (ho == hi_ ? p.in[22][(e * 32 + g) * 16 + ho] : 0.f); else KS[((size_t)g * 63 + 31) * 256 + i] = f2bf(k0[i] + s); }
                else { int di = d == 0 ? 31 + lag : 31 - lag; KS[((size_t)g * 63 + di) * 256 + (i & 255)] = f2bf(s); } }
        }
    }
}
__device__ void phase_s5a(const Params& p, char* smem) {
    int tid_ = threadIdx.x; asm volatile("" : "+v"(tid_)); const int tid = tid_, wid = tid >> 6, lane = tid & 63, fr = lane & 15, fq = lane >> 4;
    const bf16_t* UB = (const bf16_t*)(p.ws + E_UB); const bf16_t* MM = (const bf16_t*)(p.ws + OFF_TAB + T_MM); float* F = (float*)(p.ws + E_F);
    for (int it = blockIdx.x; it < 32 * 9; it += gridDim.x) { int g = it / 9, mt = it % 9; int d = wid >> 2;
        int R = mt * 64 + (wid & 3) * 16 + fr, b = R / 72, c = R % 72; size_t tok0 = (size_t)b * SALL + c * 32;
        f32x4 acc[8];
#pragma unroll
        for (int nf = 0; nf < 8; ++nf) acc[nf] = (f32x4){0.f, 0.f, 0.f, 0.f};
        const bf16_t* ub = UB + (tok0 + (fq >> 1)) * 512 + g * 16 + (fq & 1) * 8; const bf16_t* mm = MM + ((size_t)(g * 2 + d) * 128 + fr) * 512 + fq * 8;
#pragma unroll 2
        for (int ks = 0; ks < 16; ++ks) { bf16x8 af = *(const bf16x8*)(ub + (size_t)(2 * ks) * 512);
#pragma unroll
            for (int nf = 0; nf < 8; ++nf) { bf16x8 wf = *(const bf16x8*)(mm + (size_t)(nf * 16) * 512 + ks * 32); acc[nf] = __builtin_amdgcn_mfma_f32_16x16x32_bf16(wf, af, acc[nf], 0, 0, 0); } }
        float* fo = F + ((((size_t)b * 72 + c) * 32 + g) * 2 + d) * 128 + fq * 4;
#pragma unroll
        for (int nf = 0; nf < 8; ++nf) *(f32x4*)(fo + nf * 16) = acc[nf];
    }
}
constexpr int UL_STRIDE = 1040, HL_STRIDE = 528, L_HL = 80 * UL_STRIDE, L_S5B_END = L_HL + 80 * HL_STRIDE;
__device__ __forceinline__ float gelu_fast(float x) { float z = 0.7978845608028654f * (x + 0.044715f * x * x * x); return x * __builtin_amdgcn_rcpf(1.f + __builtin_amdgcn_exp2f(-2.f * 1.4426950408889634f * z)); }
__device__ void phase_s5b(const Params& p, char* smem) {
    int tid_ = threadIdx.x; asm volatile("" : "+v"(tid_)); const int tid = tid_, wid = tid >> 6, lane = tid & 63, fr = lane & 15, fq = lane >> 4;
    const bf16_t* UB = (const bf16_t*)(p.ws + E_UB); const bf16_t* NM = (const bf16_t*)(p.ws + OFF_TAB + T_NM); const bf16_t* KS = (const bf16_t*)(p.ws + OFF_TAB + T_KS);
    const float2* AP = (const float2*)(p.ws + OFF_TAB + T_AP); const float* F = (const float*)(p.ws + E_F); bf16_t* YB = (bf16_t*)(p.ws + E_YB);
    char* UL = smem; char* HL = smem + L_HL; float* FS = (float*)smem;
    for (int it = blockIdx.x; it < NB * 32; it += gridDim.x) { int b = it >> 5, g = it & 31;
        __syncthreads();
        for (int r = 0; r < 9; ++r) { int c = r * 8 + (tid >> 6); *(f32x4*)(FS + c * 256 + (tid & 63) * 4) = *(const f32x4*)(F + (((size_t)b * 72 + c) * 32 + g) * 256 + (tid & 63) * 4); }
        for (int i = tid; i < 8 * HL_STRIDE / 4; i += NTHR) ((unsigned*)(HL + 72 * HL_STRIDE))[i] = 0u;
        __syncthreads();
        if (tid < 128) { int d = tid >> 6, pp = tid & 63; float2 a32 = AP[(g * 2 + d) * 64 + pp]; float hr = 0.f, hi = 0.f;
            for (int i = 0; i < 72; ++i) { int c = d == 0 ? i : (i < 8 ? 7 - i : 79 - i);
                *(bf16_t*)(HL + c * HL_STRIDE + (d * 128 + pp) * 2) = f2bf(hr); *(bf16_t*)(HL + c * HL_STRIDE + (d * 128 + 64 + pp) * 2) = f2bf(hi);
                float fr_ = FS[c * 256 + d * 128 + pp], fi_ = FS[c * 256 + d * 128 + 64 + pp];
                float t = a32.x * hr - a32.y * hi + fr_; hi = a32.x * hi + a32.y * hr + fi_; hr = t; } }
        __syncthreads();
        for (int i = 0; i < 9; ++i) { int q = tid + 512 * i; int tok = q >> 1, half = q & 1; int c = tok >> 5, tau = tok & 31;
            *(uint4*)(UL + c * UL_STRIDE + (tau * 16 + half * 8) * 2) = *(const uint4*)(UB + ((size_t)b * SALL + tok) * 512 + g * 16 + half * 8); }
        for (int i = tid; i < 8 * UL_STRIDE / 4; i += NTHR) ((unsigned*)(UL + 72 * UL_STRIDE))[i] = 0u;
        __syncthreads();
        f32x4 acc[5][4];
#pragma unroll
        for (int mf = 0; mf < 5; ++mf)
#pragma unroll
            for (int nf = 0; nf < 4; ++nf) acc[mf][nf] = (f32x4){0.f, 0.f, 0.f, 0.f};
#pragma unroll 2
        for (int ks = 0; ks < 16; ++ks) { bf16x8 wf[4]; int tin = 2 * ks + (fq >> 1);
#pragma unroll
            for (int nf = 0; nf < 4; ++nf) { int delta = (4 * wid + nf) - tin + 31; wf[nf] = *(const bf16x8*)(KS + (((size_t)g * 63 + delta) * 16 + fr) * 16 + (fq & 1) * 8); }
#pragma unroll
            for (int mf = 0; mf < 5; ++mf) { bf16x8 af = *(const bf16x8*)(UL + (mf * 16 + fr) * UL_STRIDE + (ks * 32 + fq * 8) * 2);
#pragma unroll
                for (int nf = 0; nf < 4; ++nf) acc[mf][nf] = __builtin_amdgcn_mfma_f32_16x16x32_bf16(wf[nf], af, acc[mf][nf], 0, 0, 0); } }
#pragma unroll 2
        for (int ks = 0; ks < 8; ++ks) { bf16x8 wf[4];
#pragma unroll
            for (int nf = 0; nf < 4; ++nf) wf[nf] = *(const bf16x8*)(NM + ((size_t)g * 512 + (4 * wid + nf) * 16 + fr) * 256 + ks * 32 + fq * 8);
#pragma unroll
            for (int mf = 0; mf < 5; ++mf) { bf16x8 af = *(const bf16x8*)(HL + (mf * 16 + fr) * HL_STRIDE + (ks * 32 + fq * 8) * 2);
#pragma unroll
                for (int nf = 0; nf < 4; ++nf) acc[mf][nf] = __builtin_amdgcn_mfma_f32_16x16x32_bf16(wf[nf], af, acc[mf][nf], 0, 0, 0); } }
#pragma unroll
        for (int mf = 0; mf < 5; ++mf) { int c = mf * 16 + fr; if (c < 72) {
#pragma unroll
            for (int nf = 0; nf < 4; ++nf) { f32x4 v = acc[mf][nf];
#pragma unroll
                for (int j = 0; j < 4; ++j) v[j] = gelu_fast(v[j]);
                st_bf4(YB + ((size_t)b * SALL + c * 32 + 4 * wid + nf) * 512 + g * 16 + fq * 4, v); } } }
    }
}

__device__ void phase_mod(const Params& p, char* smem) {
    int tid_ = threadIdx.x; asm volatile("" : "+v"(tid_)); const int tid = tid_, wid = tid >> 6, lane = tid & 63;
    float* sc = (float*)smem;
    float* red = sc + 9 * 1024;
    __syncthreads();
    for (int i = tid; i < 9 * 1024; i += NTHR) { int r = i >> 10, k = i & 1023; float v = r < 8 ? p.in[1][r * 1024 + k] : p.in[3][k]; sc[i] = silu_f(v); }
    __syncthreads();
    for (int unit = blockIdx.x; unit < 4 * 48; unit += gridDim.x) { int l = unit / 48, cg = unit % 48, col = cg * 64 + lane;
        const float* W = p.in[5] + (size_t)l * 1024 * 3072 + col; float acc[9];
#pragma unroll
        for (int r = 0; r < 9; ++r) acc[r] = 0.f;
        for (int k0 = wid * 128; k0 < wid * 128 + 128; k0 += 16) { float wv[16];
#pragma unroll
            for (int i = 0; i < 16; ++i) wv[i] = W[(size_t)(k0 + i) * 3072];
#pragma unroll
            for (int i = 0; i < 16; ++i)
#pragma unroll
                for (int r = 0; r < 9; ++r) acc[r] += sc[r * 1024 + k0 + i] * wv[i]; }
#pragma unroll
        for (int r = 0; r < 9; ++r) red[(wid * 9 + r) * 64 + lane] = acc[r];
        __syncthreads();
        for (int i = tid; i < 9 * 64; i += NTHR) { int r = i >> 6, c = i & 63; float s = 0.f; for (int w = 0; w < 8; ++w) s += red[(w * 9 + r) * 64 + c];
            ((float*)(p.ws + OFF_MOD))[((size_t)l * 9 + r) * 3072 + cg * 64 + c] = s + p.in[6][l * 3072 + cg * 64 + c]; }
        __syncthreads();
    }
}
__device__ void phase_norm0(const Params& p, bf16_t* N) {
    int tid_ = threadIdx.x; asm volatile("" : "+v"(tid_)); const int tid = tid_, wid = tid >> 6, lane = tid & 63;
    const float* g = p.in[4]; float* SSX = (float*)(p.ws + OFF_SSX);
    for (int it = blockIdx.x; it < NTOK / 8; it += gridDim.x) { int r = it * 8 + wid; int b = r / SALL, s = r - b * SALL;
        bf16_t* xr = resid_row(p, r);
        const float* src = (s < CTX ? p.in[2] + (size_t)(b * CTX + s) * D : p.in[0] + (size_t)(b * SEQ + (s - CTX)) * D);
        const float* mod = (const float*)(p.ws + OFF_MOD) + (size_t)(s < CTX ? 8 : b) * 3072;
        f32x4 v[4]; float ss = 0.f;
#pragma unroll
        for (int i = 0; i < 4; ++i) { v[i] = *(const f32x4*)(src + lane * 4 + 256 * i); ss += v[i][0] * v[i][0] + v[i][1] * v[i][1] + v[i][2] * v[i][2] + v[i][3] * v[i][3]; }
#pragma unroll
        for (int o = 32; o; o >>= 1) ss += __shfl_xor(ss, o);
        if (lane < 16) SSX[(size_t)r * 16 + lane] = lane == 0 ? ss : 0.f;
#pragma unroll
        for (int i = 0; i < 4; ++i) { int k = lane * 4 + 256 * i; st_bf4(xr + k, v[i]);
            f32x4 gg = *(const f32x4*)(g + k), sc = *(const f32x4*)(mod + 1024 + k); f32x4 y;
#pragma unroll
            for (int j = 0; j < 4; ++j) y[j] = v[i][j] * gg[j] * (1.f + sc[j]);
            st_bf4(N + (size_t)r * 1024 + k, y); }
    }
}
__device__ void phase_shw(const Params& p) {
    int tid_ = threadIdx.x; asm volatile("" : "+v"(tid_)); const int tid = tid_, wid = tid >> 6, lane = tid & 63;
    const float* MOD = (const float*)(p.ws + OFF_MOD); float* SHW = (float*)(p.ws + OFF_SHW); float* GM = (float*)(p.ws + OFF_GM); const bf16_t* wb = (const bf16_t*)(p.ws + OFF_WBF);
    for (int i = blockIdx.x * NTHR + tid; i < 4 * 9 * 1024; i += gridDim.x * NTHR) { int l = i / 9216, r = (i / 1024) % 9, k = i & 1023; GM[i] = p.in[4][l * 1024 + k] * (1.f + MOD[((size_t)l * 9 + r) * 3072 + 1024 + k]); }
    const int gw = blockIdx.x * 8 + wid, nw = gridDim.x * 8;
    for (int c = gw; c < 2 * (3072 + 1792); c += nw) { int l, col; const bf16_t* W;
        if (c < 2 * 3072) { int e = c / 3072; col = c % 3072; l = 2 * e; W = wb + e * WE_SZ + WE_IN + (size_t)col * 1024; }
        else { int cc = c - 2 * 3072; int o = cc / 1792; col = cc % 1792; l = 2 * o + 1; W = wb + WO_BASE + o * WO_SZ + WO_IN + (size_t)col * 1024; }
        f32x4 w0, w1, w2, w3; { bf16x8 q0 = *(const bf16x8*)(W + lane * 16), q1 = *(const bf16x8*)(W + lane * 16 + 8); f32x4 t0, t1, t2, t3;
            u32x4v u0 = *(u32x4v*)&q0, u1 = *(u32x4v*)&q1;
            w0[0] = __uint_as_float(u0.x << 16); w0[1] = __uint_as_float(u0.x & 0xffff0000u); w0[2] = __uint_as_float(u0.y << 16); w0[3] = __uint_as_float(u0.y & 0xffff0000u);
            w1[0] = __uint_as_float(u0.z << 16); w1[1] = __uint_as_float(u0.z & 0xffff0000u); w1[2] = __uint_as_float(u0.w << 16); w1[3] = __uint_as_float(u0.w & 0xffff0000u);
            w2[0] = __uint_as_float(u1.x << 16); w2[1] = __uint_as_float(u1.x & 0xffff0000u); w2[2] = __uint_as_float(u1.y << 16); w2[3] = __uint_as_float(u1.y & 0xffff0000u);
            w3[0] = __uint_as_float(u1.z << 16); w3[1] = __uint_as_float(u1.z & 0xffff0000u); w3[2] = __uint_as_float(u1.w << 16); w3[3] = __uint_as_float(u1.w & 0xffff0000u); }
#pragma unroll 1
        for (int r = 0; r < 9; ++r) { const float* sh = MOD + ((size_t)l * 9 + r) * 3072 + lane * 16;
            f32x4 s0 = *(const f32x4*)sh, s1 = *(const f32x4*)(sh + 4), s2 = *(const f32x4*)(sh + 8), s3 = *(const f32x4*)(sh + 12); float a = 0.f;
#pragma unroll
            for (int j = 0; j < 4; ++j) a += s0[j] * w0[j] + s1[j] * w1[j] + s2[j] * w2[j] + s3[j] * w3[j];
#pragma unroll
            for (int o = 32; o; o >>= 1) a += __shfl_xor(a, o);
            if (lane == 0) SHW[((size_t)l * 9 + r) * 3072 + col] = a; }
    }
}
__device__ void phase_final(const Params& p) {
    int tid_ = threadIdx.x; asm volatile("" : "+v"(tid_)); const int tid = tid_, wid = tid >> 6, lane = tid & 63; const float* g = p.in[32];
    for (int it = blockIdx.x; it < NB * SEQ / 8; it += gridDim.x) { const size_t r = (size_t)(it * 8 + wid); const bf16_t* x = (const bf16_t*)(p.ws + OFF_X16) + r * 1024; float* o = p.xout + r * 1024;
        f32x4 v[4]; float ss = 0.f;
#pragma unroll
        for (int i = 0; i < 2; ++i) { const u32x4v q = *(const u32x4v*)(x + lane * 8 + 512 * i);
            v[2 * i][0] = __uint_as_float(q.x << 16); v[2 * i][1] = __uint_as_float(q.x & 0xffff0000u); v[2 * i][2] = __uint_as_float(q.y << 16); v[2 * i][3] = __uint_as_float(q.y & 0xffff0000u);
            v[2 * i + 1][0] = __uint_as_float(q.z << 16); v[2 * i + 1][1] = __uint_as_float(q.z & 0xffff0000u); v[2 * i + 1][2] = __uint_as_float(q.w << 16); v[2 * i + 1][3] = __uint_as_float(q.w & 0xffff0000u); }
#pragma unroll
        for (int i = 0; i < 4; ++i) ss += v[i][0] * v[i][0] + v[i][1] * v[i][1] + v[i][2] * v[i][2] + v[i][3] * v[i][3];
#pragma unroll
        for (int o2 = 32; o2; o2 >>= 1) ss += __shfl_xor(ss, o2);
        float rstd = 1.0f / sqrtf(ss * (1.f / 1024.f) + 1e-6f);
#pragma unroll
        for (int i = 0; i < 4; ++i) { int k = lane * 8 + 512 * (i >> 1) + 4 * (i & 1); f32x4 gg = *(const f32x4*)(g + k); f32x4 y;
#pragma unroll
            for (int j = 0; j < 4; ++j) y[j] = v[i][j] * rstd * gg[j];
            *(f32x4*)(o + k) = y; }
    }
}


#define XB_TMO      128
#define XB_XCNT(j)  (256  + 64 * (j))
#define XB_XSUB(j)  (1280 + 64 * (j))
#define XB_XGEN(j)  (2304 + 64 * (j))
#define XB_TOP      3328
#define XB_TOPGEN   3392
#define XCD_BAR_WORDS 3456
#define XB_SPIN_CAP (1u << 22)
#define LAS __attribute__((address_space(3)))
__device__ __forceinline__ unsigned xb_ld(unsigned* p)              { return __hip_atomic_load(p, __ATOMIC_RELAXED, __HIP_MEMORY_SCOPE_AGENT); }
__device__ __forceinline__ unsigned xb_add(unsigned* p, unsigned v) { return __hip_atomic_fetch_add(p, v, __ATOMIC_RELAXED, __HIP_MEMORY_SCOPE_AGENT); }
__device__ __forceinline__ unsigned xb_xcc_id() { return (unsigned)__builtin_amdgcn_s_getreg((3 << 11) | 20) & 0xFu; }
#define XB_SPIN(cond, bar) do { unsigned _sp = 0; while (cond) { __builtin_amdgcn_s_sleep(1); \
    if ((++_sp & 255u) == 0u) { if (xb_ld(&(bar)[XB_TMO])) break; if (_sp > XB_SPIN_CAP) { atomicAdd(&(bar)[XB_TMO], 1u); break; } } } } while (0)
struct XcdBarrier { unsigned* bar; unsigned x; volatile LAS unsigned* st; };
__device__ __forceinline__ XcdBarrier xcd_barrier_post(unsigned* bar, volatile LAS unsigned* st) {
    XcdBarrier b; b.bar = bar; b.x = xb_xcc_id(); b.st = st;
    if (threadIdx.x == 0) (void)xb_add(&bar[XB_XCNT(b.x)], 1u);
    return b;
}
__device__ __forceinline__ void xcd_barrier_complete(unsigned* bar, unsigned x, unsigned& nloc, unsigned& nx) {
    const unsigned G = gridDim.x * gridDim.y * gridDim.z;
    unsigned sum, cnt, mine, sp = 0u;
    for (;;) {
        sum = 0u; cnt = 0u; mine = 0u;
#pragma unroll 1
        for (unsigned j = 0; j < 16; ++j) { const unsigned c = xb_ld(&bar[XB_XCNT(j)]); sum += c; cnt += (c > 0u) ? 1u : 0u; }
        mine = xb_ld(&bar[XB_XCNT(x)]);
        if (sum == G) break;
        __builtin_amdgcn_s_sleep(1);
        if ((++sp & 255u) == 0u) { if (xb_ld(&bar[XB_TMO])) break; if (sp > XB_SPIN_CAP) { atomicAdd(&bar[XB_TMO], 1u); break; } }
    }
    nloc = mine > 0u ? mine : 1u; nx = cnt > 0u ? cnt : 1u;
}
__device__ __forceinline__ void xcd_barrier(const XcdBarrier& b) {
    asm volatile("s_waitcnt vmcnt(0)" ::: "memory");
    __syncthreads();
    if (threadIdx.x == 0) {
        unsigned* bar = b.bar;
        __builtin_amdgcn_s_waitcnt(0);
        unsigned nloc = b.st[0], nx = b.st[1];
        if (nloc == 0u) { xcd_barrier_complete(bar, b.x, nloc, nx); b.st[0] = nloc; b.st[1] = nx; }
        const unsigned old = xb_add(&bar[XB_XSUB(b.x)], 1u);
        const unsigned gen = old / nloc;
        if (old + 1u == (gen + 1u) * nloc) {
            __builtin_amdgcn_fence(__ATOMIC_RELEASE, "agent");
            asm volatile("s_waitcnt vmcnt(0)" ::: "memory");
            const unsigned og = xb_add(&bar[XB_TOP], 1u);
            const unsigned tg = og / nx;
            if (og + 1u == (tg + 1u) * nx) xb_add(&bar[XB_TOPGEN], 1u);
            else XB_SPIN(xb_ld(&bar[XB_TOPGEN]) == tg, bar);
            __builtin_amdgcn_fence(__ATOMIC_ACQUIRE, "agent");
            xb_add(&bar[XB_XGEN(b.x)], 1u);
            asm volatile("s_waitcnt vmcnt(0)" ::: "memory");
        } else {
            XB_SPIN(xb_ld(&bar[XB_XGEN(b.x)]) == gen, bar);
            __builtin_amdgcn_fence(__ATOMIC_ACQUIRE, "agent");
            asm volatile("s_waitcnt vmcnt(0)" ::: "memory");
        }
    }
    __syncthreads();
}

namespace cg = cooperative_groups;
#define GRID_SYNC() do { int nb_ = (PROBE == 12) ? 2 : 1; asm volatile("" : "+s"(nb_)); for (int i_ = 0; i_ < nb_; ++i_) xcd_barrier(xb); } while (0)
#ifndef PROBE
#define PROBE 0
#endif
#ifndef PV
#define PV 1
#endif
__global__ void __launch_bounds__(NTHR) mega(Params p_arg) {
    extern __shared__ __attribute__((aligned(16))) char smem[];
    const Params& p = *(const Params*)__builtin_amdgcn_kernarg_segment_ptr();
    cg::grid_group grid = cg::this_grid();
    char* ws = p.ws; const bf16_t* wb = (const bf16_t*)(ws + OFF_WBF);
    const float2* rtab = (const float2*)(ws + OFF_ROPE);
    volatile LAS unsigned* xst = (volatile LAS unsigned*)(smem + SMEM_BYTES - 16);
    if (threadIdx.x == 0) { xst[0] = 0u; xst[1] = 0u; }
    __syncthreads();
    XcdBarrier xb = xcd_barrier_post((unsigned*)(ws + OFF_BAR), xst);
    if (p.ws == nullptr) grid.sync();
#pragma unroll 1
    for (int l = -1; l < DEPTH; ++l) {
        const int nsub = l < 0 ? 1 : ((l & 1) ? 4 : (l == 0 ? 6 : 5));
#pragma unroll 1
        for (int sub = 0; sub < nsub; ++sub) {
            char* ws = p.ws; asm volatile("" : "+s"(ws));
            const bf16_t* wb = (const bf16_t*)(ws + OFF_WBF); const float2* rtab = (const float2*)(ws + OFF_ROPE);
            const float* SSX = (const float*)(ws + OFF_SSX); bf16_t* ANX = (bf16_t*)(ws + OFF_ACT);
            const float* mod = (const float*)(ws + OFF_MOD) + (size_t)(l < 0 ? 0 : l) * 9 * 3072;
            const float* shw_l = (const float*)(ws + OFF_SHW) + (size_t)(l < 0 ? 0 : l) * 9 * 3072;
            const float* gm_next = (l >= 0 && l + 1 < DEPTH) ? (const float*)(ws + OFF_GM) + (size_t)(l + 1) * 9 * 1024 : nullptr;
            if (l < 0) { phase_prep_weights(p, smem); phase_mod(p, smem); }
            else if ((l & 1) == 0) {
                const int e = l >> 1; const bf16_t* we = wb + e * WE_SZ;
                const int s2 = (l == 0) ? sub : sub + 1;
                if (s2 == 0) { phase_norm0(p, ANX); phase_shw(p); }
                else if (s2 == 1) gemm_phase<4, 4>((const bf16_t*)(ws + E_N), 1024, we + WE_IN, 1024, NTOK, 3072, 1024, VEpiEvenIn{(bf16_t*)p.xout, (bf16_t*)(ws + E_UB), (bf16_t*)(ws + E_MRG), SSX, shw_l}, smem, rtab);
                else if (s2 == 2) { phase_conv(p, e); gemm_phase<3, 8, VEpiS5F, 1>((const bf16_t*)(ws + E_UB), 0, (const bf16_t*)(ws + OFF_TAB + T_MM), 512, 576, 8192, 512, VEpiS5F{(float*)(ws + E_F)}, smem, rtab); }
                else if (s2 == 3) { phase_lru(p, e, smem, 0); phase_s5b(p, smem); }
                else if (s2 == 4) gemm_phase<3, 1>((const bf16_t*)(ws + E_YB), 512, we + WE_GLU, 512, NTOK, 512, 512, VEpiGlu{(const bf16_t*)(ws + E_YB), (bf16_t*)(ws + E_MRG), p.in[24] + e * 512}, smem, rtab);
                else gemm_phase<3, 2>((const bf16_t*)(ws + E_MRG), 1536, we + WE_OUT, 1536, NTOK, 1024, 1536, VEpiResid{p, mod, gm_next, ANX, (float*)(ws + OFF_SSX)}, smem, rtab);
            } else {
                const int o = l >> 1; const bf16_t* wo = wb + WO_BASE + o * WO_SZ; float* SSP = (float*)(ws + O_SSP);
                if (sub == 0) gemm_phase<4, 2>((const bf16_t*)(ws + O_N), 1024, wo + WO_IN, 1024, NTOK, 1792, 1024, VEpiMlaIn{(bf16_t*)(ws + O_CQ), (bf16_t*)(ws + O_CKV), (bf16_t*)(ws + O_KR), (bf16_t*)(ws + O_MSG), SSP, SSX, shw_l}, smem, rtab);
                else if (sub == 1) {
                    gemm_phase<3, 1>((const bf16_t*)(ws + O_CQ), 384, wo + WO_UQ, 384, NTOK, 1536, 384, VEpiRowScale{(bf16_t*)p.xout, QW, SSP, 0, 6, 1.f / 384.f, 192}, smem, rtab);
                    gemm_phase<3, 1>((const bf16_t*)(ws + O_CKV), 256, wo + WO_UKV, 256, NTOK, 2048, 256, VEpiRowScale{(bf16_t*)(ws + O_KV), KVW, SSP, 6, 4, 1.f / 256.f, 0}, smem, rtab);
                }
                else if (sub == 2) phase_attn(p, l < DEPTH - 1, smem);
                else gemm_phase<3, 2>((const bf16_t*)(ws + O_MSG), 1024, wo + WO_OUT, 1024, NTOK, 1024, 1024, VEpiResid{p, mod, gm_next, ANX, (float*)(ws + OFF_SSX)}, smem, rtab);
            }
            { const int tabe = (l == 0 && sub == 0) ? 0 : ((l == 1 && sub == 1) ? 1 : -1);
              if (tabe >= 0) phase_s5_tables(p, tabe, smem); }
            xcd_barrier(xb);
        }
    }
    phase_final(p);
}

extern "C" void kernel_launch(void* const* d_in, const int* in_sizes, int n_in, void* d_out, int out_size, void* d_ws, size_t ws_size, hipStream_t stream) {
    if (n_in != 33 || ws_size < WS_NEED) { fprintf(stderr, "kernel_launch: bad args n_in=%d ws=%zu need=%zu\n", n_in, ws_size, (size_t)WS_NEED); return; }
    Params p{}; for (int i = 0; i < 33; ++i) p.in[i] = (const float*)d_in[i]; p.xout = (float*)d_out; p.ws = (char*)d_ws;
    static int grid_blocks = 0;
    if (!grid_blocks) {
        if (hipFuncSetAttribute((const void*)mega, hipFuncAttributeMaxDynamicSharedMemorySize, SMEM_BYTES) != hipSuccess) { fprintf(stderr, "kernel_launch: hipFuncSetAttribute failed\n"); return; }
        int dev = 0, cus = 0, per_cu = 0;
        (void)hipGetDevice(&dev); (void)hipDeviceGetAttribute(&cus, hipDeviceAttributeMultiprocessorCount, dev);
        (void)hipOccupancyMaxActiveBlocksPerMultiprocessor(&per_cu, mega, NTHR, SMEM_BYTES);
        if (per_cu < 1 || cus < 8) { fprintf(stderr, "kernel_launch: occupancy query gave %d blocks/CU on %d CUs\n", per_cu, cus); return; }
        grid_blocks = (cus / 8) * 8;
    }
    (void)hipMemsetAsync((char*)d_ws + OFF_BAR, 0, XCD_BAR_WORDS * 4, stream);
    void* args[] = {&p};
    hipError_t e = hipLaunchCooperativeKernel((const void*)mega, dim3(grid_blocks), dim3(NTHR), args, SMEM_BYTES, stream);
    if (e != hipSuccess) fprintf(stderr, "kernel_launch: cooperative launch failed: %s (grid %d)\n", hipGetErrorString(e), grid_blocks);
}
```

Before: 1.976 ms.

## Rework GEMM DMA staging, MFMA interleave, and attention softmax/epilogue scheduling

The GEMM now issues global-to-LDS loads through inline asm using scalar base plus per-lane voffset with wave-uniform LDS destinations. It also interleaves single MFMAs with individual LDS fragment reads and raises priority for the upper waves. The attention kernel splits waves into two lag groups with wider per-wave K/V issue, overlaps early softmax exponentials with QK MFMAs, and keeps the rescale factor in registers instead of LDS. Its output epilogue is vectorised with permlane swaps, and the GLU GEMM tile drops from MF=3 to MF=2. These changes aim to cut address arithmetic, LDS round trips and MFMA pipeline stalls, at the cost of fragile hand scheduling and m0 clobbering in inline asm.

Measured after the change: 1.901 ms. 1.04x faster.

```diff
diff --git a/kernel.hip b/kernel.hip
--- a/kernel.hip
+++ b/kernel.hip
@@ -155,24 +155,30 @@
     static_assert(3 * STAGE <= SMEM_BYTES - 16, "gemm lds");
     int tid_ = threadIdx.x; asm volatile("" : "+v"(tid_)); const int tid = tid_, wid = tid >> 6, lane = tid & 63, wm = wid >> 1, wn = wid & 1, fr = lane & 15, fq = lane >> 4;
     const int nM = M / BM, nN = N / 128, nk = K / 64;
+    const int widu = __builtin_amdgcn_readfirstlane(wid);
     const int xcd = blockIdx.x & 7, jw = blockIdx.x >> 3, nj = gridDim.x >> 3;
     constexpr int MGC = 8 / NG; const int ng = xcd % NG, mg = xcd / NG, gn = nN / NG;
     const int npx = (nM - mg + MGC - 1) / MGC;
     const int ldr = tid >> 3, ldc = ((tid & 7) ^ (ldr & 7)) << 3;
     const int ldrB = (ldr & ~31) | (8 * ((ldr & 15) >> 2) + 4 * ((ldr & 31) >> 4) + (ldr & 3));
+    const unsigned voA = (unsigned)(ldr * lda + ldc) * 2u, voB = (unsigned)(ldrB * ldb + ldc) * 2u;
 #define GEMM_AROW(pmx, pnx, i_) (AMODE == 0 ? A + (size_t)((pmx) * BM + (i_) * 64 + ldr) * lda + ldc \
         : A + ((size_t)(((pmx) * BM + (i_) * 64 + ldr) / 72) * SALL + (((pmx) * BM + (i_) * 64 + ldr) % 72) * 32 + (ldc >> 4)) * 512 + ((pnx) >> 1) * 16 + (ldc & 15))
-#define GEMM_STAGE(buf, k0) do { char* As_ = smem + (buf) * STAGE; char* Bs_ = As_ + A_BYTES; \
-        _Pragma("unroll") for (int i_ = 0; i_ < MF; ++i_) __builtin_amdgcn_global_load_lds((const unsigned*)(Ag[i_] + (AMODE == 0 ? (k0) : (k0) * 32)), (__attribute__((address_space(3))) unsigned*)(As_ + tid * 16 + i_ * 8192), 16, 0, 0); \
-        _Pragma("unroll") for (int i_ = 0; i_ < 2; ++i_) __builtin_amdgcn_global_load_lds((const unsigned*)(Bg + (size_t)(i_ * 64) * ldb + (k0)), (__attribute__((address_space(3))) unsigned*)(Bs_ + tid * 16 + i_ * 8192), 16, 0, 0); } while (0)
+#define GEMM_DMA(sbase, voff, dst) asm volatile("s_mov_b32 m0, %2\n\ts_nop 0\n\tglobal_load_lds_dwordx4 %0, %1" :: "v"(voff), "s"(sbase), "s"((unsigned)(uintptr_t)(dst)) : "memory", "m0")
+#define GEMM_STAGE_A(buf, k0) do { char* As_ = smem + (buf) * STAGE; \
+        if constexpr (AMODE == 0) { _Pragma("unroll") for (int i_ = 0; i_ < MF; ++i_) GEMM_DMA(Aub + ((size_t)(i_ * 64) * lda + (k0)) * 2, voA, As_ + widu * 1024 + i_ * 8192); } \
+        else { _Pragma("unroll") for (int i_ = 0; i_ < MF; ++i_) __builtin_amdgcn_global_load_lds((const unsigned*)(Ag[i_] + (k0) * 32), (__attribute__((address_space(3))) unsigned*)(As_ + widu * 1024 + i_ * 8192), 16, 0, 0); } } while (0)
+#define GEMM_STAGE_B(buf, k0) do { char* Bs_ = smem + (buf) * STAGE + A_BYTES; \
+        if constexpr (AMODE == 0) { _Pragma("unroll") for (int i_ = 0; i_ < 2; ++i_) GEMM_DMA(Bub + ((size_t)(i_ * 64) * ldb + (k0)) * 2, voB, Bs_ + widu * 1024 + i_ * 8192); } \
+        else { _Pragma("unroll") for (int i_ = 0; i_ < 2; ++i_) __builtin_amdgcn_global_load_lds((const unsigned*)(Bg + (size_t)(i_ * 64) * ldb + (k0)), (__attribute__((address_space(3))) unsigned*)(Bs_ + widu * 1024 + i_ * 8192), 16, 0, 0); } } while (0)
+#define GEMM_STAGE(buf, k0) do { GEMM_STAGE_A(buf, k0); GEMM_STAGE_B(buf, k0); } while (0)
 #define GEMM_LOADF(AF, WF, bufi, ks) do { const char* As_ = smem + (bufi) * STAGE; const char* Bs_ = As_ + A_BYTES; \
         _Pragma("unroll") for (int n_ = 0; n_ < 4; ++n_) { int row_ = wn * 64 + n_ * 16 + fr; WF[n_] = *(const bf16x8*)(Bs_ + row_ * 128 + ((((ks) * 4 + fq) ^ (row_ & 7)) << 4)); } \
         _Pragma("unroll") for (int m_ = 0; m_ < MF; ++m_) { int row_ = wm * (16 * MF) + m_ * 16 + fr; AF[m_] = *(const bf16x8*)(As_ + row_ * 128 + ((((ks) * 4 + fq) ^ (row_ & 7)) << 4)); } } while (0)
 #define SBAR() __builtin_amdgcn_sched_barrier(0)
-#define GEMM_STAGE_A(buf, k0) do { char* As_ = smem + (buf) * STAGE; \
-        _Pragma("unroll") for (int i_ = 0; i_ < MF; ++i_) __builtin_amdgcn_global_load_lds((const unsigned*)(Ag[i_] + (AMODE == 0 ? (k0) : (k0) * 32)), (__attribute__((address_space(3))) unsigned*)(As_ + tid * 16 + i_ * 8192), 16, 0, 0); } while (0)
-#define GEMM_STAGE_B(buf, k0) do { char* Bs_ = smem + (buf) * STAGE + A_BYTES; \
-        _Pragma("unroll") for (int i_ = 0; i_ < 2; ++i_) __builtin_amdgcn_global_load_lds((const unsigned*)(Bg + (size_t)(i_ * 64) * ldb + (k0)), (__attribute__((address_space(3))) unsigned*)(Bs_ + tid * 16 + i_ * 8192), 16, 0, 0); } while (0)
+#define GEMM_MMA1(m_, n_, AF, WF) acc[m_][n_] = __builtin_amdgcn_mfma_f32_16x16x32_bf16(WF[n_], AF[m_], acc[m_][n_], 0, 0, 0)
+#define GEMM_LDW1(WF, n_, bufi, ks) do { const char* Bs_ = smem + (bufi) * STAGE + A_BYTES; int row_ = wn * 64 + (n_) * 16 + fr; WF[n_] = *(const bf16x8*)(Bs_ + row_ * 128 + ((((ks) * 4 + fq) ^ (row_ & 7)) << 4)); } while (0)
+#define GEMM_LDA1(AF, m_, bufi, ks) do { const char* As_ = smem + (bufi) * STAGE; int row_ = wm * (16 * MF) + (m_) * 16 + fr; AF[m_] = *(const bf16x8*)(As_ + row_ * 128 + ((((ks) * 4 + fq) ^ (row_ & 7)) << 4)); } while (0)
 #define GEMM_LOADW(WF, bufi, ks) do { const char* Bs_ = smem + (bufi) * STAGE + A_BYTES; \
         _Pragma("unroll") for (int n_ = 0; n_ < 4; ++n_) { int row_ = wn * 64 + n_ * 16 + fr; WF[n_] = *(const bf16x8*)(Bs_ + row_ * 128 + ((((ks) * 4 + fq) ^ (row_ & 7)) << 4)); } } while (0)
 #define GEMM_LOADA(AF, bufi, ks) do { const char* As_ = smem + (bufi) * STAGE; \
@@ -183,6 +189,7 @@
         __builtin_amdgcn_s_setprio(0); } while (0)
 #define GEMM_TILE(itx, PM, PN) do { PM = mg + MGC * ((itx) / gn); PN = ng * gn + (itx) % gn; } while (0)
     const int nitems = npx * gn;
+    if (__builtin_amdgcn_readfirstlane(wid) >= 4) __builtin_amdgcn_s_setprio(1);
     int it = jw;
     if (it < nitems) {
         int pm, pn; GEMM_TILE(it, pm, pn);
@@ -190,6 +197,7 @@
 #pragma unroll
         for (int i = 0; i < MF; ++i) Ag[i] = GEMM_AROW(pm, pn, i);
         const bf16_t* Bg = Bt + (size_t)(pn * 128 + ldrB) * ldb + ldc;
+        const char* Aub = (const char*)(A + (size_t)(pm * BM) * lda); const char* Bub = (const char*)(Bt + (size_t)(pn * 128) * ldb);
         __syncthreads();
         GEMM_STAGE(0, 0); if (nk > 1) GEMM_STAGE(1, 64);
     }
@@ -205,6 +213,7 @@
 #pragma unroll
         for (int i = 0; i < MF; ++i) Ag[i] = GEMM_AROW(pm, pn, i);
         const bf16_t* Bg = Bt + (size_t)(bcol + ldrB) * ldb + ldc;
+        const char* Aub = (const char*)(A + (size_t)brow * lda); const char* Bub = (const char*)(Bt + (size_t)bcol * ldb);
         asm volatile("s_waitcnt vmcnt(0)" ::: "memory");
         asm volatile("" ::: "memory"); __builtin_amdgcn_s_barrier(); asm volatile("" ::: "memory");
         bf16x8 a0[MF], w0[4], a1[MF], w1[4];
@@ -213,9 +222,13 @@
         int buf = 0;
         for (int kt = 0; kt < nk; ++kt) {
             const bool more = kt + 2 < nk; int nb2 = buf + 2; if (nb2 >= 3) nb2 -= 3;
-            SBAR(); GEMM_MMA_ROW(0, a0, w0); SBAR(); GEMM_LOADW(w1, buf, 1); SBAR();
-            if (MF > 1) { GEMM_MMA_ROW(1, a0, w0); SBAR(); }
-            GEMM_LOADA(a1, buf, 1); SBAR();
+            SBAR();
+#pragma unroll
+            for (int n_ = 0; n_ < 4; ++n_) { GEMM_MMA1(0, n_, a0, w0); SBAR(); GEMM_LDW1(w1, n_, buf, 1); SBAR(); }
+            if (MF > 1) {
+#pragma unroll
+                for (int n_ = 0; n_ < 4; ++n_) { GEMM_MMA1(1, n_, a0, w0); SBAR(); if (n_ < MF) { GEMM_LDA1(a1, n_, buf, 1); SBAR(); } } }
+            else { GEMM_LOADA(a1, buf, 1); SBAR(); }
             if (more) GEMM_STAGE_A(nb2, (kt + 2) * 64);
             SBAR();
             if (MF > 2) { GEMM_MMA_ROW(2, a0, w0); SBAR(); }
@@ -230,10 +243,13 @@
             asm volatile("" ::: "memory"); __builtin_amdgcn_s_barrier(); asm volatile("" ::: "memory");
             int nb = buf + 1; if (nb >= 3) nb -= 3;
             const bool nxt = kt + 1 < nk;
-            SBAR(); GEMM_MMA_ROW(0, a1, w1); SBAR(); if (nxt) GEMM_LOADW(w0, nb, 0); SBAR();
-            if (MF > 1) { GEMM_MMA_ROW(1, a1, w1); SBAR(); }
-            if (nxt) GEMM_LOADA(a0, nb, 0);
             SBAR();
+#pragma unroll
+            for (int n_ = 0; n_ < 4; ++n_) { GEMM_MMA1(0, n_, a1, w1); SBAR(); if (nxt) { GEMM_LDW1(w0, n_, nb, 0); SBAR(); } }
+            if (MF > 1) {
+#pragma unroll
+                for (int n_ = 0; n_ < 4; ++n_) { GEMM_MMA1(1, n_, a1, w1); SBAR(); if (nxt && n_ < MF) { GEMM_LDA1(a0, n_, nb, 0); SBAR(); } } }
+            else { if (nxt) GEMM_LOADA(a0, nb, 0); SBAR(); }
             if (MF > 2) { GEMM_MMA_ROW(2, a1, w1); SBAR(); }
             if (MF > 3) { GEMM_MMA_ROW(3, a1, w1); SBAR(); }
             __builtin_amdgcn_s_waitcnt(0xC07F);
@@ -259,7 +275,8 @@
             { const bf16_t* Ag[MF];
 #pragma unroll
               for (int i = 0; i < MF; ++i) Ag[i] = GEMM_AROW(pm2, pn2, i);
-              const bf16_t* Bg = Bg2; GEMM_STAGE(0, 0); if (nk > 1) GEMM_STAGE(1, 64); } }
+              const bf16_t* Bg = Bg2; const char* Aub = (const char*)(A + (size_t)(pm2 * BM) * lda); const char* Bub = (const char*)(Bt + (size_t)(pn2 * 128) * ldb);
+              GEMM_STAGE(0, 0); if (nk > 1) GEMM_STAGE(1, 64); } }
         const int row0 = brow + wm * (16 * MF), col0 = bcol + wn * 64;
         if constexpr (Epi::HAS_PRE) {
 #pragma unroll
@@ -296,8 +313,13 @@
             for (int g = 0; g < 2; ++g) epi.vec8(rc, row, col0 + 32 * g + 8 * fq, acc[m][2 * g], acc[m][2 * g + 1]); }
         }
     }
+    __builtin_amdgcn_s_setprio(0);
 #undef GEMM_AROW
 #undef GEMM_STAGE
+#undef GEMM_MMA1
+#undef GEMM_LDW1
+#undef GEMM_LDA1
+#undef GEMM_DMA
 #undef GEMM_LOADF
 #undef GEMM_MMA
 #undef GEMM_STAGE_A
@@ -409,6 +431,31 @@
 #pragma unroll
     for (int r = 0; r < 16; ++r) p0[r] = __builtin_amdgcn_exp2f(p0[r]);
 }
+__device__ __forceinline__ void sm_early2(f32x16& p0, int r, float mC, float& pmax0, bool early) {
+    constexpr float C = ATT_SCALE * 1.4426950408889634f;
+    pmax0 = fmaxf(fmaxf(pmax0, p0[r]), p0[r + 1]);
+    if (early) { p0[r] = __builtin_amdgcn_exp2f(fmaf(p0[r], C, mC)); p0[r + 1] = __builtin_amdgcn_exp2f(fmaf(p0[r + 1], C, mC)); } }
+__device__ __forceinline__ void sm_rest(f32x16& p0, f32x16& p1, float pmax0, bool early, float& m_reg, float& mn, float& alpha) {
+    constexpr float C = ATT_SCALE * 1.4426950408889634f;
+    float pmax = pmax0;
+#pragma unroll
+    for (int r = 0; r < 16; ++r) pmax = fmaxf(pmax, p1[r]);
+    { auto rr = __builtin_amdgcn_permlane32_swap(__float_as_uint(pmax), __float_as_uint(pmax), false, false);
+      pmax = fmaxf(__uint_as_float(rr[0]), __uint_as_float(rr[1])); }
+    const float m_old = m_reg;
+    if (__builtin_expect(__all(pmax - m_reg <= ATT_THR / ATT_SCALE), 1)) { mn = m_reg; alpha = 1.f; }
+    else { mn = fmaxf(m_reg, pmax); alpha = __builtin_amdgcn_exp2f((m_reg - mn) * C); m_reg = mn;
+        if (early) {
+#pragma unroll
+            for (int r = 0; r < 16; ++r) p0[r] *= alpha; } }
+    float mnC = -mn * C;
+    if (!early) {
+#pragma unroll
+        for (int r = 0; r < 16; ++r) p0[r] = __builtin_amdgcn_exp2f(fmaf(p0[r], C, mnC)); }
+#pragma unroll
+    for (int r = 0; r < 16; ++r) p1[r] = fmaf(p1[r], C, mnC);
+    (void)m_old;
+}
 __device__ __forceinline__ void finishSM(f32x16& p0, f32x16& p1, float alpha, float& l_reg, bf16x8& pa0, bf16x8& pa1, bf16x8& pa2, bf16x8& pa3) {
 #pragma unroll
     for (int r = 0; r < 16; ++r) p1[r] = __builtin_amdgcn_exp2f(p1[r]);
@@ -437,21 +484,21 @@
     s16x4 a0 = TRV(0, 0, 0), a1 = TRV(0, 0, 1), a2 = TRV(0, 1, 0), a3 = TRV(0, 1, 1), a4 = TRV(0, 2, 0), a5 = TRV(0, 2, 1), a6 = TRV(0, 3, 0), a7 = TRV(0, 3, 1);
     s16x4 b0 = TRV(1, 0, 0), b1 = TRV(1, 0, 1), b2 = TRV(1, 1, 0), b3 = TRV(1, 1, 1), b4 = TRV(1, 2, 0), b5 = TRV(1, 2, 1), b6 = TRV(1, 3, 0), b7 = TRV(1, 3, 1);
     asm volatile("s_waitcnt lgkmcnt(8)" ::: "memory"); SBAR();
-    o[0] = __builtin_amdgcn_mfma_f32_32x32x16_bf16(pa0, PKV(a0, a1), o[0], 0, 0, 0); o[0] = __builtin_amdgcn_mfma_f32_32x32x16_bf16(pa1, PKV(a2, a3), o[0], 0, 0, 0);
-    o[0] = __builtin_amdgcn_mfma_f32_32x32x16_bf16(pa2, PKV(a4, a5), o[0], 0, 0, 0); o[0] = __builtin_amdgcn_mfma_f32_32x32x16_bf16(pa3, PKV(a6, a7), o[0], 0, 0, 0);
-    SBAR();
-    a0 = TRV(2, 0, 0); a1 = TRV(2, 0, 1); a2 = TRV(2, 1, 0); a3 = TRV(2, 1, 1); a4 = TRV(2, 2, 0); a5 = TRV(2, 2, 1); a6 = TRV(2, 3, 0); a7 = TRV(2, 3, 1);
+    o[0] = __builtin_amdgcn_mfma_f32_32x32x16_bf16(PKV(a0, a1), pa0, o[0], 0, 0, 0); SBAR(); a0 = TRV(2, 0, 0); a1 = TRV(2, 0, 1); SBAR();
+    o[0] = __builtin_amdgcn_mfma_f32_32x32x16_bf16(PKV(a2, a3), pa1, o[0], 0, 0, 0); SBAR(); a2 = TRV(2, 1, 0); a3 = TRV(2, 1, 1); SBAR();
+    o[0] = __builtin_amdgcn_mfma_f32_32x32x16_bf16(PKV(a4, a5), pa2, o[0], 0, 0, 0); SBAR(); a4 = TRV(2, 2, 0); a5 = TRV(2, 2, 1); SBAR();
+    o[0] = __builtin_amdgcn_mfma_f32_32x32x16_bf16(PKV(a6, a7), pa3, o[0], 0, 0, 0); SBAR(); a6 = TRV(2, 3, 0); a7 = TRV(2, 3, 1);
     asm volatile("s_waitcnt lgkmcnt(8)" ::: "memory"); SBAR();
-    o[1] = __builtin_amdgcn_mfma_f32_32x32x16_bf16(pa0, PKV(b0, b1), o[1], 0, 0, 0); o[1] = __builtin_amdgcn_mfma_f32_32x32x16_bf16(pa1, PKV(b2, b3), o[1], 0, 0, 0);
-    o[1] = __builtin_amdgcn_mfma_f32_32x32x16_bf16(pa2, PKV(b4, b5), o[1], 0, 0, 0); o[1] = __builtin_amdgcn_mfma_f32_32x32x16_bf16(pa3, PKV(b6, b7), o[1], 0, 0, 0);
-    SBAR();
-    b0 = TRV(3, 0, 0); b1 = TRV(3, 0, 1); b2 = TRV(3, 1, 0); b3 = TRV(3, 1, 1); b4 = TRV(3, 2, 0); b5 = TRV(3, 2, 1); b6 = TRV(3, 3, 0); b7 = TRV(3, 3, 1);
+    o[1] = __builtin_amdgcn_mfma_f32_32x32x16_bf16(PKV(b0, b1), pa0, o[1], 0, 0, 0); SBAR(); b0 = TRV(3, 0, 0); b1 = TRV(3, 0, 1); SBAR();
+    o[1] = __builtin_amdgcn_mfma_f32_32x32x16_bf16(PKV(b2, b3), pa1, o[1], 0, 0, 0); SBAR(); b2 = TRV(3, 1, 0); b3 = TRV(3, 1, 1); SBAR();
+    o[1] = __builtin_amdgcn_mfma_f32_32x32x16_bf16(PKV(b4, b5), pa2, o[1], 0, 0, 0); SBAR(); b4 = TRV(3, 2, 0); b5 = TRV(3, 2, 1); SBAR();
+    o[1] = __builtin_amdgcn_mfma_f32_32x32x16_bf16(PKV(b6, b7), pa3, o[1], 0, 0, 0); SBAR(); b6 = TRV(3, 3, 0); b7 = TRV(3, 3, 1);
     asm volatile("s_waitcnt lgkmcnt(8)" ::: "memory"); SBAR();
-    o[2] = __builtin_amdgcn_mfma_f32_32x32x16_bf16(pa0, PKV(a0, a1), o[2], 0, 0, 0); o[2] = __builtin_amdgcn_mfma_f32_32x32x16_bf16(pa1, PKV(a2, a3), o[2], 0, 0, 0);
-    o[2] = __builtin_amdgcn_mfma_f32_32x32x16_bf16(pa2, PKV(a4, a5), o[2], 0, 0, 0); o[2] = __builtin_amdgcn_mfma_f32_32x32x16_bf16(pa3, PKV(a6, a7), o[2], 0, 0, 0);
+    o[2] = __builtin_amdgcn_mfma_f32_32x32x16_bf16(PKV(a0, a1), pa0, o[2], 0, 0, 0); o[2] = __builtin_amdgcn_mfma_f32_32x32x16_bf16(PKV(a2, a3), pa1, o[2], 0, 0, 0);
+    o[2] = __builtin_amdgcn_mfma_f32_32x32x16_bf16(PKV(a4, a5), pa2, o[2], 0, 0, 0); o[2] = __builtin_amdgcn_mfma_f32_32x32x16_bf16(PKV(a6, a7), pa3, o[2], 0, 0, 0);
     asm volatile("s_waitcnt lgkmcnt(0)" ::: "memory"); SBAR();
-    o[3] = __builtin_amdgcn_mfma_f32_32x32x16_bf16(pa0, PKV(b0, b1), o[3], 0, 0, 0); o[3] = __builtin_amdgcn_mfma_f32_32x32x16_bf16(pa1, PKV(b2, b3), o[3], 0, 0, 0);
-    o[3] = __builtin_amdgcn_mfma_f32_32x32x16_bf16(pa2, PKV(b4, b5), o[3], 0, 0, 0); o[3] = __builtin_amdgcn_mfma_f32_32x32x16_bf16(pa3, PKV(b6, b7), o[3], 0, 0, 0);
+    o[3] = __builtin_amdgcn_mfma_f32_32x32x16_bf16(PKV(b0, b1), pa0, o[3], 0, 0, 0); o[3] = __builtin_amdgcn_mfma_f32_32x32x16_bf16(PKV(b2, b3), pa1, o[3], 0, 0, 0);
+    o[3] = __builtin_amdgcn_mfma_f32_32x32x16_bf16(PKV(b4, b5), pa2, o[3], 0, 0, 0); o[3] = __builtin_amdgcn_mfma_f32_32x32x16_bf16(PKV(b6, b7), pa3, o[3], 0, 0, 0);
 }
 #undef TRV
 #undef PKV
@@ -468,32 +515,37 @@
     { const bf16_t* Qw = Qb + (size_t)(wid * 32 + r32) * QW + hi * 8;
 #pragma unroll
       for (int d0 = 0; d0 < 12; ++d0) qr[d0] = *(const bf16x8*)(Qw + d0 * 16); }
-    int offK[2], offV[2], offR;
-#pragma unroll
-    for (int i = 0; i < 2; ++i) { int pc = 2 * wid + i; int row = 4 * pc + (lane >> 4); offK[i] = row * KVW + (((lane & 15) ^ (row & 15)) << 3);
+    const int lag = __builtin_amdgcn_readfirstlane(wid >> 2);
+    const int iw = (wid & 3);
+    const int iwu = __builtin_amdgcn_readfirstlane(iw);
+    int offK[4], offV[4], offR[2];
+#pragma unroll
+    for (int i = 0; i < 4; ++i) { int pc = 4 * iw + i; int row = 4 * pc + (lane >> 4); offK[i] = row * KVW + (((lane & 15) ^ (row & 15)) << 3);
         int L = pc * 1024 + lane * 16; int st = L >> 9, e = (L & 511) >> 1; int kk = (st >> 2) * 8 + (e >> 5), c = (st & 3) * 32 + (e & 31); int k = (kk & ~0xC) | ((kk & 4) << 1) | ((kk & 8) >> 1);
         offV[i] = k * KVW + c; }
-    { int row = 8 * wid + (lane >> 3); offR = row * 64 + (((lane & 7) ^ RSWZF(row)) << 3); }
+#pragma unroll
+    for (int i = 0; i < 2; ++i) { int row = 8 * (2 * iw + i) + (lane >> 3); offR[i] = row * 64 + (((lane & 7) ^ RSWZF(row)) << 3); }
+#define AT_DMA(sbase, voff, dst) asm volatile("s_mov_b32 m0, %2\n\ts_nop 0\n\tglobal_load_lds_dwordx4 %0, %1" :: "v"(voff), "s"(sbase), "s"((unsigned)(uintptr_t)(dst)) : "memory", "m0")
 #define AT_ISSUE(t) do { const int b_ = (t) % 3; const size_t kb_ = (size_t)(t) * 64; \
-        _Pragma("unroll") for (int i_ = 0; i_ < 2; ++i_) { \
-            __builtin_amdgcn_global_load_lds((const unsigned*)(Kn + kb_ * KVW + offK[i_]), (__attribute__((address_space(3))) unsigned*)(K_lds + b_ * SHM_K + (2 * wid + i_) * 1024 + lane * 16), 16, 0, 0); \
-            __builtin_amdgcn_global_load_lds((const unsigned*)(Vh + kb_ * KVW + offV[i_]), (__attribute__((address_space(3))) unsigned*)(V_lds + b_ * SHM_V + (2 * wid + i_) * 1024 + lane * 16), 16, 0, 0); } \
-        __builtin_amdgcn_global_load_lds((const unsigned*)(Kr + kb_ * 64 + offR), (__attribute__((address_space(3))) unsigned*)(R_lds + b_ * SHM_R + wid * 1024 + lane * 16), 16, 0, 0); } while (0)
+        const char* kb2_ = (const char*)(Kn + kb_ * KVW); const char* vb2_ = (const char*)(Vh + kb_ * KVW); const char* rb2_ = (const char*)(Kr + kb_ * 64); \
+        _Pragma("unroll") for (int i_ = 0; i_ < 4; ++i_) { \
+            AT_DMA(kb2_, (unsigned)(offK[i_] * 2), K_lds + b_ * SHM_K + (4 * iwu + i_) * 1024); \
+            AT_DMA(vb2_, (unsigned)(offV[i_] * 2), V_lds + b_ * SHM_V + (4 * iwu + i_) * 1024); } \
+        _Pragma("unroll") for (int i_ = 0; i_ < 2; ++i_) \
+            AT_DMA(rb2_, (unsigned)(offR[i_] * 2), R_lds + b_ * SHM_R + (2 * iwu + i_) * 1024); } while (0)
 #define AT_BAR() do { asm volatile("" ::: "memory"); __builtin_amdgcn_s_barrier(); asm volatile("" ::: "memory"); } while (0)
     const int vb0 = (int)(uintptr_t)V_lds + v_rd_base(lane);
     const int NT = nkeys / 64;
     __syncthreads();
-    const int lag = __builtin_amdgcn_readfirstlane(wid >> 2);
-    AT_ISSUE(0); AT_ISSUE(1); AT_ISSUE(2);
-    asm volatile("s_waitcnt vmcnt(10)" ::: "memory");
+    if (lag) { AT_ISSUE(0); AT_ISSUE(1); AT_ISSUE(2); asm volatile("s_waitcnt vmcnt(20)" ::: "memory"); }
     AT_BAR();
     if (lag) AT_BAR();
     int bj = 0;
     for (int j = 0; j < NT; ++j) {
 #define AT_TOP_ODD() do { if (j >= 1 && j + 2 < NT) AT_ISSUE(j + 2); } while (0)
-#define AT_END_ODD() do { if (j + 1 < NT) { if (j + 2 < NT) asm volatile("s_waitcnt vmcnt(5)" ::: "memory"); else asm volatile("s_waitcnt vmcnt(0)" ::: "memory"); } } while (0)
+#define AT_END_ODD() do { if (j + 1 < NT) { if (j + 2 < NT) asm volatile("s_waitcnt vmcnt(10)" ::: "memory"); else asm volatile("s_waitcnt vmcnt(0)" ::: "memory"); } } while (0)
         if (lag) AT_TOP_ODD();
-        f32x16 p0, p1;
+        f32x16 p0, p1; float pmax0 = -3.0e38f; const bool early_j = j > 0;
 #pragma unroll
         for (int r = 0; r < 16; ++r) { p0[r] = 0.f; p1[r] = 0.f; }
         {
@@ -502,35 +554,40 @@
 #define KRD(dst, addr, OFF) asm volatile("ds_read_b128 %0, %1 offset:%2" : "=v"(dst) : "v"(addr), "i"(OFF) : "memory")
 #define KADDR(d0_) ((d0_) < 8 ? (kb0 ^ ((d0_) << 5)) : (rb0 ^ (((d0_) - 8) << 5)))
 #define KISSUE(A_, B_, d0_) do { const int ad_ = KADDR(d0_); if ((d0_) < 8) { KRD(A_, ad_, 0); KRD(B_, ad_, 8192); } else { KRD(A_, ad_, 0); KRD(B_, ad_, 4096); } } while (0)
-          bf16x8 k0a, k0b, k1a, k1b;
-          KISSUE(k0a, k0b, 0); KISSUE(k1a, k1b, 1);
-#define QSTEP(A_, B_, d0_) do { \
-              if ((d0_) <= 10) asm volatile("s_waitcnt lgkmcnt(2)" ::: "memory"); else asm volatile("s_waitcnt lgkmcnt(0)" ::: "memory"); \
+#define KRDH(dst, hs_) do { if ((hs_) < 12) KRD(dst, KADDR(hs_), 0); else if ((hs_) - 12 < 8) KRD(dst, KADDR((hs_) - 12), 8192); else KRD(dst, KADDR((hs_) - 12), 4096); } while (0)
+          bf16x8 f0, f1, f2, f3;
+          KRDH(f0, 0); KRDH(f1, 1); KRDH(f2, 2); KRDH(f3, 3);
+          const bool early = j > 0; const float mCe = -m_reg * (ATT_SCALE * 1.4426950408889634f);
+#define HSTEP(F_, hs_) do { \
+              if ((hs_) <= 20) asm volatile("s_waitcnt lgkmcnt(3)" ::: "memory"); else if ((hs_) == 21) asm volatile("s_waitcnt lgkmcnt(2)" ::: "memory"); \
+              else if ((hs_) == 22) asm volatile("s_waitcnt lgkmcnt(1)" ::: "memory"); else asm volatile("s_waitcnt lgkmcnt(0)" ::: "memory"); \
               SBAR(); \
-              p0 = __builtin_amdgcn_mfma_f32_32x32x16_bf16(A_, qr[(d0_)], p0, 0, 0, 0); p1 = __builtin_amdgcn_mfma_f32_32x32x16_bf16(B_, qr[(d0_)], p1, 0, 0, 0); \
+              if ((hs_) < 12) p0 = __builtin_amdgcn_mfma_f32_32x32x16_bf16(F_, qr[(hs_) % 12], p0, 0, 0, 0); else p1 = __builtin_amdgcn_mfma_f32_32x32x16_bf16(F_, qr[(hs_) % 12], p1, 0, 0, 0); \
               SBAR(); \
-              if ((d0_) + 2 < 12) KISSUE(A_, B_, (d0_) + 2); } while (0)
-          QSTEP(k0a, k0b, 0); QSTEP(k1a, k1b, 1); QSTEP(k0a, k0b, 2); QSTEP(k1a, k1b, 3); QSTEP(k0a, k0b, 4); QSTEP(k1a, k1b, 5);
-          QSTEP(k0a, k0b, 6); QSTEP(k1a, k1b, 7); QSTEP(k0a, k0b, 8); QSTEP(k1a, k1b, 9); QSTEP(k0a, k0b, 10); QSTEP(k1a, k1b, 11);
-#undef QSTEP
+              if ((hs_) + 4 < 24) KRDH(F_, (hs_) + 4); \
+              if ((hs_) >= 14 && (hs_) < 22) { sm_early2(p0, 2 * ((hs_) - 14), mCe, pmax0, early); SBAR(); } } while (0)
+          HSTEP(f0, 0); HSTEP(f1, 1); HSTEP(f2, 2); HSTEP(f3, 3); HSTEP(f0, 4); HSTEP(f1, 5); HSTEP(f2, 6); HSTEP(f3, 7); HSTEP(f0, 8); HSTEP(f1, 9); HSTEP(f2, 10); HSTEP(f3, 11);
+          HSTEP(f0, 12); HSTEP(f1, 13); HSTEP(f2, 14); HSTEP(f3, 15); HSTEP(f0, 16); HSTEP(f1, 17); HSTEP(f2, 18); HSTEP(f3, 19); HSTEP(f0, 20); HSTEP(f1, 21); HSTEP(f2, 22); HSTEP(f3, 23);
+#undef HSTEP
+#undef KRDH
+#define QSTEP_UNUSED
+#undef QSTEP_UNUSED
 #undef KISSUE
 #undef KADDR
 #undef KRD
         }
+        float mn, alpha;
+        sm_rest(p0, p1, pmax0, early_j, m_reg, mn, alpha); SBAR();
         if (lag) AT_END_ODD();
         AT_BAR();
-        if (!lag) AT_TOP_ODD();
-        float mn, alpha;
-        partialSM(p0, p1, m_reg, mn, alpha);
-        if (__any(alpha < 1.f)) { if (hi == 0) al_l[r32] = alpha; asm volatile("s_waitcnt lgkmcnt(0)" ::: "memory");
+        if (__any(alpha < 1.f)) {
 #pragma unroll
             for (int d = 0; d < 4; ++d)
 #pragma unroll
-                for (int r = 0; r < 16; ++r) o[d][r] *= al_l[crow(r, hi)]; }
+                for (int r = 0; r < 16; ++r) o[d][r] *= alpha; }
         bf16x8 pa0, pa1, pa2, pa3;
         finishSM(p0, p1, alpha, l_reg, pa0, pa1, pa2, pa3); SBAR();
         pv_all(o, vb0 + bj * SHM_V, pa0, pa1, pa2, pa3);
-        if (!lag) AT_END_ODD();
         AT_BAR();
         bj = bj == 2 ? 0 : bj + 1;
     }
@@ -538,21 +595,29 @@
 #undef AT_TOP_ODD
 #undef AT_END_ODD
 #undef AT_ISSUE
+#undef AT_DMA
 #undef AT_BAR
-    if (hi == 0) li_l[r32] = l_reg; asm volatile("s_waitcnt lgkmcnt(0)" ::: "memory");
-    float rli[16];
-#pragma unroll
-    for (int r = 0; r < 16; ++r) rli[r] = 1.0f / li_l[crow(r, hi)];
-    bf16_t* Ow = Og + (size_t)(wid * 32) * 1024;
-    bf16_t gt[16][4];
-#pragma unroll
-    for (int r = 0; r < 16; ++r) { int orow = crow(r, hi);
-#pragma unroll
-        for (int d0 = 0; d0 < 4; ++d0) gt[r][d0] = __builtin_nontemporal_load(Ow + (size_t)orow * 1024 + d0 * 32 + r32); }
-#pragma unroll
-    for (int r = 0; r < 16; ++r) { int orow = crow(r, hi);
-#pragma unroll
-        for (int d0 = 0; d0 < 4; ++d0) { bf16_t* m = Ow + (size_t)orow * 1024 + d0 * 32 + r32; float val = o[d0][r] * rli[r] * bf2f(gt[r][d0]); if (!dry) *m = f2bf(val); else asm volatile("" :: "v"(val)); } }
+    const float rl = 1.0f / l_reg;
+    bf16_t* Ow = Og + (size_t)(wid * 32 + r32) * 1024 + hi * 8;
+    u32x4 gq[4][2];
+#pragma unroll
+    for (int d0 = 0; d0 < 4; ++d0)
+#pragma unroll
+        for (int pp = 0; pp < 2; ++pp) gq[d0][pp] = __builtin_nontemporal_load((const u32x4*)(Ow + d0 * 32 + 16 * pp));
+#pragma unroll
+    for (int d0 = 0; d0 < 4; ++d0)
+#pragma unroll
+        for (int pp = 0; pp < 2; ++pp) { const u32x4 gw = gq[d0][pp];
+            auto g02 = __builtin_amdgcn_permlane32_swap(gw[0], gw[2], false, false); auto g13 = __builtin_amdgcn_permlane32_swap(gw[1], gw[3], false, false);
+            const unsigned ga0 = g02[0], ga1 = g13[0], gb0 = g02[1], gb1 = g13[1];
+            const int ra = 8 * pp, rb = 8 * pp + 4;
+            const unsigned a0 = cvtpk(o[d0][ra + 0] * rl * __uint_as_float(ga0 << 16), o[d0][ra + 1] * rl * __uint_as_float(ga0 & 0xffff0000u));
+            const unsigned a1 = cvtpk(o[d0][ra + 2] * rl * __uint_as_float(ga1 << 16), o[d0][ra + 3] * rl * __uint_as_float(ga1 & 0xffff0000u));
+            const unsigned b0 = cvtpk(o[d0][rb + 0] * rl * __uint_as_float(gb0 << 16), o[d0][rb + 1] * rl * __uint_as_float(gb0 & 0xffff0000u));
+            const unsigned b1 = cvtpk(o[d0][rb + 2] * rl * __uint_as_float(gb1 << 16), o[d0][rb + 3] * rl * __uint_as_float(gb1 & 0xffff0000u));
+            auto s0 = __builtin_amdgcn_permlane32_swap(a0, b0, false, false); auto s1 = __builtin_amdgcn_permlane32_swap(a1, b1, false, false);
+            const u32x4 w = {s0[0], s1[0], s0[1], s1[1]};
+            if (!dry) *(u32x4*)(Ow + d0 * 32 + 16 * pp) = w; else asm volatile("" :: "v"(w)); }
 }
 __device__ void phase_attn(const Params& p, bool with_ctx, char* smem, bool dry = false) {
     char* ws = p.ws; const bf16_t* Q = (const bf16_t*)p.xout; const bf16_t* KV = (const bf16_t*)(ws + O_KV); const bf16_t* KR = (const bf16_t*)(ws + O_KR); bf16_t* MSG = (bf16_t*)(ws + O_MSG);
@@ -631,10 +696,10 @@
         if (fr == 15) { CAR[fq * 2] = 0.f; CAR[fq * 2 + 1] = 0.f; }
 #define LRU_ISSUE(s_) do { char* slot_ = lds + ((s_) % LRU_R) * LRU_SLOT; \
             _Pragma("unroll") for (int i_ = 0; i_ < 4; ++i_) { int trow_ = 16 * wid + 4 * i_ + (lane >> 4); size_t grow_ = rb + lru_chain_s(d, (s_) * LRU_TOK + trow_); \
-                __builtin_amdgcn_global_load_lds((const unsigned*)(U + grow_ * 1024 + h * 128 + (((lane & 15) ^ (trow_ & 15)) << 3)), (__attribute__((address_space(3))) unsigned*)(slot_ + (4 * wid + i_) * 1024 + lane * 16), 16, 0, 0); } \
+                __builtin_amdgcn_global_load_lds((const unsigned*)(U + grow_ * 1024 + h * 128 + (((lane & 15) ^ (trow_ & 15)) << 3)), (__attribute__((address_space(3))) unsigned*)(slot_ + (4 * wid + i_) * 1024), 16, 0, 0); } \
             if (d == 1) { size_t gr2_ = rb + lru_chain_s(d, (s_) * LRU_TOK + 16 * wid + (lane >> 2)); \
-                __builtin_amdgcn_global_load_lds((const unsigned*)(HF + gr2_ * 1024 + h * 128 + q4 * 32 + (lane & 3) * 8), (__attribute__((address_space(3))) unsigned*)(slot_ + 32768 + wid * 1024 + lane * 16), 16, 0, 16); \
-                __builtin_amdgcn_global_load_lds((const unsigned*)(MRG + gr2_ * 1536 + h * 128 + q4 * 32 + (lane & 3) * 8), (__attribute__((address_space(3))) unsigned*)(slot_ + 40960 + wid * 1024 + lane * 16), 16, 0, 0); } } while (0)
+                __builtin_amdgcn_global_load_lds((const unsigned*)(HF + gr2_ * 1024 + h * 128 + q4 * 32 + (lane & 3) * 8), (__attribute__((address_space(3))) unsigned*)(slot_ + 32768 + wid * 1024), 16, 0, 16); \
+                __builtin_amdgcn_global_load_lds((const unsigned*)(MRG + gr2_ * 1536 + h * 128 + q4 * 32 + (lane & 3) * 8), (__attribute__((address_space(3))) unsigned*)(slot_ + 40960 + wid * 1024), 16, 0, 0); } } while (0)
 #define LRU_WAIT() do { if (d == 1) asm volatile("s_waitcnt vmcnt(6)" ::: "memory"); else asm volatile("s_waitcnt vmcnt(4)" ::: "memory"); } while (0)
         { for (int s = 0; s < LRU_D; ++s) LRU_ISSUE(s); LRU_WAIT(); }
         asm volatile("" ::: "memory"); __builtin_amdgcn_s_barrier(); asm volatile("" ::: "memory");
@@ -1016,7 +1081,7 @@
                 else if (s2 == 1) gemm_phase<4, 4>((const bf16_t*)(ws + E_N), 1024, we + WE_IN, 1024, NTOK, 3072, 1024, VEpiEvenIn{(bf16_t*)p.xout, (bf16_t*)(ws + E_UB), (bf16_t*)(ws + E_MRG), SSX, shw_l}, smem, rtab);
                 else if (s2 == 2) { phase_conv(p, e); gemm_phase<3, 8, VEpiS5F, 1>((const bf16_t*)(ws + E_UB), 0, (const bf16_t*)(ws + OFF_TAB + T_MM), 512, 576, 8192, 512, VEpiS5F{(float*)(ws + E_F)}, smem, rtab); }
                 else if (s2 == 3) { phase_lru(p, e, smem, 0); phase_s5b(p, smem); }
-                else if (s2 == 4) gemm_phase<3, 1>((const bf16_t*)(ws + E_YB), 512, we + WE_GLU, 512, NTOK, 512, 512, VEpiGlu{(const bf16_t*)(ws + E_YB), (bf16_t*)(ws + E_MRG), p.in[24] + e * 512}, smem, rtab);
+                else if (s2 == 4) gemm_phase<2, 1>((const bf16_t*)(ws + E_YB), 512, we + WE_GLU, 512, NTOK, 512, 512, VEpiGlu{(const bf16_t*)(ws + E_YB), (bf16_t*)(ws + E_MRG), p.in[24] + e * 512}, smem, rtab);
                 else gemm_phase<3, 2>((const bf16_t*)(ws + E_MRG), 1536, we + WE_OUT, 1536, NTOK, 1024, 1536, VEpiResid{p, mod, gm_next, ANX, (float*)(ws + OFF_SSX)}, smem, rtab);
             } else {
                 const int o = l >> 1; const bf16_t* wo = wb + WO_BASE + o * WO_SZ; float* SSP = (float*)(ws + O_SSP);
```
